# Kernel tuning notes

Hardware: AMD Instinct MI355X
Metric: run time of the kernel (lower is better)

Reference implementation:

```python
"""Hybrid post-norm (DeepNorm) decoder layer with adaLN conditioning.

Sub-layer 1 (token mixing): differential attention (NoPE, causal) and a chunkwise mLSTM
matrix memory run in parallel on the same adaLN-modulated input. Each branch is projected
to D_MODEL, the branches are merged by per-channel sigmoid gates, and a single output
projection follows.
Sub-layer 2 (channel mixing): PEER product-key retrieval over N_KEYS^2 single-neuron experts.
Each sub-layer: h = LN(x)*(1+scale)+shift ; x <- LN_affine(ALPHA*x + gate*sublayer(h)).

Inputs:  x (BATCH, SEQ, D_MODEL), c (BATCH, D_MODEL), plus the parameters in setup_inputs().
Output:  (BATCH, SEQ, D_MODEL)
"""
import math
import jax, jax.numpy as jnp
from jax import lax
import numpy as np

D_MODEL = 1024
BATCH = 32
SEQ = 2048
DEPTH = 1

DA_HEADS = 8
DA_DK = 64
DA_DV = 2 * DA_DK
Q_BLOCK = 128
ML_HEADS = 4
ML_DK = 128
ML_DV = 256
ML_CHUNK = 128
CONV_K = 4
PEER_HEADS = 8
PEER_TOPK = 16
N_KEYS = 128
N_EXPERTS = N_KEYS * N_KEYS
PEER_DKEY = 128
PEER_CHUNK = 128

DA_QK_W = DA_HEADS * 2 * DA_DK
DA_V_W = DA_HEADS * DA_DV
ML_QK_W = ML_HEADS * ML_DK
ML_V_W = ML_HEADS * ML_DV
IN_SIZES = (DA_QK_W, DA_QK_W, DA_V_W, ML_QK_W, ML_QK_W, ML_V_W, ML_V_W,
            ML_HEADS, ML_HEADS, D_MODEL, D_MODEL)
IN_W = sum(IN_SIZES)

ALPHA = (2 * DEPTH) ** 0.25
BETA = (8 * DEPTH) ** -0.25
LN_EPS = 1e-5


def _split_cols(z, sizes):
    idx = np.cumsum(np.array(sizes))[:-1].tolist()
    return jnp.split(z, idx, axis=-1)


def _layer_norm(x):
    xf = x.astype(jnp.float32)
    mu = jnp.mean(xf, axis=-1, keepdims=True)
    var = jnp.mean(jnp.square(xf - mu), axis=-1, keepdims=True)
    return ((xf - mu) * lax.rsqrt(var + LN_EPS)).astype(x.dtype)


def _rms_norm(x, g):
    xf = x.astype(jnp.float32)
    y = xf * lax.rsqrt(jnp.mean(jnp.square(xf), axis=-1, keepdims=True) + LN_EPS)
    return y * g.astype(jnp.float32)


def _causal_depthwise_conv(x, w, b):
    C = x.shape[-1]
    y = lax.conv_general_dilated(x, w[:, None, :].astype(x.dtype), window_strides=(1,),
                                 padding=[(CONV_K - 1, 0)],
                                 dimension_numbers=('NWC', 'WIO', 'NWC'),
                                 feature_group_count=C)
    return y + b


def _diff_attention(q, k, v, lam, subln_g, lambda_init):
    dtype = v.dtype
    q = jnp.transpose(q, (0, 2, 3, 1, 4))
    k = jnp.transpose(k, (0, 2, 3, 1, 4))
    v = jnp.transpose(v, (0, 2, 1, 3)).astype(jnp.float32)
    S = q.shape[3]
    lamf = lam.astype(jnp.float32)
    lam_val = (jnp.exp(jnp.sum(lamf[0] * lamf[1])) - jnp.exp(jnp.sum(lamf[2] * lamf[3]))
               + lambda_init)
    scale = DA_DK ** -0.5
    outs = []
    for blk in range(S // Q_BLOCK):
        q0 = blk * Q_BLOCK
        kend = q0 + Q_BLOCK
        qb = q[:, :, :, q0:kend]
        kb = k[:, :, :, :kend]
        s = jnp.einsum('bhmqd,bhmkd->bhmqk', qb, kb).astype(jnp.float32) * scale
        mask = jnp.arange(kend)[None, :] <= (q0 + jnp.arange(Q_BLOCK))[:, None]
        p = jax.nn.softmax(jnp.where(mask, s, -jnp.inf), axis=-1)
        a = p[:, :, 0] - lam_val * p[:, :, 1]
        outs.append(jnp.einsum('bhqk,bhkd->bhqd', a, v[:, :, :kend]))
    o = jnp.concatenate(outs, axis=2)
    o = _rms_norm(o, subln_g) * (1.0 - lambda_init)
    B = o.shape[0]
    return jnp.transpose(o, (0, 2, 1, 3)).reshape(B, S, DA_HEADS * DA_DV).astype(dtype)


def _mlstm(q, k, v, i_pre, f_pre, norm_g):
    dtype = v.dtype
    B, S, H, _ = q.shape
    L = ML_CHUNK
    NC = S // L
    q = q.astype(jnp.float32)
    k = k.astype(jnp.float32) * (ML_DK ** -0.5)
    v = v.astype(jnp.float32)
    ig = i_pre.astype(jnp.float32)
    lf = jax.nn.log_sigmoid(f_pre.astype(jnp.float32))

    def to_chunks(t):
        return jnp.transpose(t.reshape(B, NC, L, H, t.shape[-1]), (1, 0, 3, 2, 4))

    def g_chunks(t):
        return jnp.transpose(t.reshape(B, NC, L, H), (1, 0, 3, 2))

    causal = jnp.tril(jnp.ones((L, L), dtype=bool))

    def step(carry, inp):
        C, n, m = carry
        qc, kc, vc, ic, fc = inp
        b = jnp.cumsum(fc, axis=-1)
        Dm = b[..., :, None] - b[..., None, :] + ic[..., None, :]
        Dm = jnp.where(causal, Dm, -jnp.inf)
        m_inter = b + m[..., None]
        m_t = jnp.maximum(m_inter, jnp.max(Dm, axis=-1))
        W = jnp.exp(Dm - m_t[..., None])
        P = W * jnp.einsum('bhtd,bhsd->bhts', qc, kc)
        inter = jnp.exp(m_inter - m_t)
        num = (jnp.einsum('bhts,bhsv->bhtv', P, vc)
               + inter[..., None] * jnp.einsum('bhvd,bhtd->bhtv', C, qc))
        nq = jnp.sum(P, axis=-1) + inter * jnp.einsum('bhd,bhtd->bht', n, qc)
        h = num / jnp.maximum(jnp.abs(nq), jnp.exp(-m_t))[..., None]
        m_new = m_t[..., -1]
        decay = jnp.exp(b[..., -1] + m - m_new)
        w_s = jnp.exp(b[..., -1:] - b + ic - m_new[..., None])
        C_new = decay[..., None, None] * C + jnp.einsum('bhsv,bhsd->bhvd', vc * w_s[..., None], kc)
        n_new = decay[..., None] * n + jnp.einsum('bhs,bhsd->bhd', w_s, kc)
        return (C_new, n_new, m_new), h

    init = (jnp.zeros((B, H, ML_DV, ML_DK), jnp.float32),
            jnp.zeros((B, H, ML_DK), jnp.float32),
            jnp.zeros((B, H), jnp.float32))
    _, hs = lax.scan(step, init, (to_chunks(q), to_chunks(k), to_chunks(v), g_chunks(ig), g_chunks(lf)))
    h = jnp.transpose(hs, (1, 0, 3, 2, 4)).reshape(B, S, H, ML_DV)
    h = _rms_norm(h, norm_g.reshape(H, ML_DV))
    return h.reshape(B, S, H * ML_DV).astype(dtype)


def _peer(h, w_q, sub_keys, u_tab, v_tab):
    B, S, D = h.shape
    T = B * S
    ht = h.reshape(T, D)
    q = (ht @ w_q).reshape(T, PEER_HEADS, 2, PEER_DKEY // 2)
    s = jnp.einsum('thpd,pnd->thpn', q, sub_keys).astype(jnp.float32)
    sv, si = lax.top_k(s, PEER_TOPK)
    cand = (sv[:, :, 0, :, None] + sv[:, :, 1, None, :]).reshape(T, PEER_HEADS, PEER_TOPK * PEER_TOPK)
    cv, ci = lax.top_k(cand, PEER_TOPK)
    i1 = jnp.take_along_axis(si[:, :, 0], ci // PEER_TOPK, axis=-1)
    i2 = jnp.take_along_axis(si[:, :, 1], ci % PEER_TOPK, axis=-1)
    eidx = i1 * N_KEYS + i2
    g = jax.nn.softmax(cv, axis=-1)
    nch = T // PEER_CHUNK

    def expert_block(args):
        hc, ec, gc = args
        uc = u_tab[ec]
        act = jax.nn.gelu(jnp.einsum('cd,chkd->chk', hc, uc), approximate=False)
        vc = v_tab[ec]
        return jnp.einsum('chk,chkd->cd', (gc * act).astype(hc.dtype), vc)

    out = lax.map(expert_block, (ht.reshape(nch, PEER_CHUNK, D),
                                 eidx.reshape(nch, PEER_CHUNK, PEER_HEADS, PEER_TOPK),
                                 g.reshape(nch, PEER_CHUNK, PEER_HEADS, PEER_TOPK)))
    return out.reshape(B, S, D)


def setup_inputs(seed: int = 0) -> dict:
    key = jax.random.key(seed)
    ks = jax.random.split(key, 26)
    f32 = jnp.float32
    nrm = lambda k, shape, s: jax.random.normal(k, shape, f32) * s
    gain = lambda k, shape: 1.0 + 0.02 * jax.random.normal(k, shape, f32)
    b_if = jnp.stack([0.1 * jax.random.normal(ks[4], (DEPTH, ML_HEADS), f32),
                      jnp.linspace(3.0, 6.0, ML_HEADS, dtype=f32)[None, :]
                      + 0.1 * jax.random.normal(ks[5], (DEPTH, ML_HEADS), f32)], axis=1)
    return {
        "x": nrm(ks[0], (BATCH, SEQ, D_MODEL), 1.0),
        "c": nrm(ks[1], (BATCH, D_MODEL), 1.0),
        "w_ada": nrm(ks[2], (DEPTH, D_MODEL, 6 * D_MODEL), 0.5 * D_MODEL ** -0.5),
        "b_ada": nrm(ks[3], (DEPTH, 6 * D_MODEL), 0.02),
        "w_in": nrm(ks[6], (DEPTH, D_MODEL, IN_W), D_MODEL ** -0.5),
        "b_if": b_if,
        "conv_w": nrm(ks[7], (DEPTH, CONV_K, 2 * ML_QK_W), CONV_K ** -0.5),
        "conv_b": nrm(ks[8], (DEPTH, 2 * ML_QK_W), 0.02),
        "da_lambda": nrm(ks[9], (DEPTH, 4, DA_DK), 0.1),
        "da_subln_g": gain(ks[10], (DEPTH, DA_DV)),
        "ml_norm_g": gain(ks[11], (DEPTH, ML_V_W)),
        "w_br_attn": nrm(ks[12], (DEPTH, DA_V_W, D_MODEL), BETA * DA_V_W ** -0.5),
        "w_br_mlstm": nrm(ks[13], (DEPTH, ML_V_W, D_MODEL), BETA * ML_V_W ** -0.5),
        "w_out": nrm(ks[14], (DEPTH, D_MODEL, D_MODEL), BETA * D_MODEL ** -0.5),
        "ln1_g": gain(ks[15], (DEPTH, D_MODEL)),
        "ln1_b": nrm(ks[16], (DEPTH, D_MODEL), 0.02),
        "peer_wq": nrm(ks[17], (DEPTH, D_MODEL, PEER_HEADS * PEER_DKEY), D_MODEL ** -0.5),
        "peer_keys": nrm(ks[18], (DEPTH, 2, N_KEYS, PEER_DKEY // 2), (PEER_DKEY // 2) ** -0.5),
        "peer_u": nrm(ks[19], (DEPTH, N_EXPERTS, D_MODEL), D_MODEL ** -0.5),
        "peer_v": nrm(ks[20], (DEPTH, N_EXPERTS, D_MODEL), BETA * PEER_HEADS ** -0.5),
        "ln2_g": gain(ks[21], (DEPTH, D_MODEL)),
        "ln2_b": nrm(ks[22], (DEPTH, D_MODEL), 0.02),
    }


def reference(x, c, w_ada, b_ada, w_in, b_if, conv_w, conv_b, da_lambda, da_subln_g,
              ml_norm_g, w_br_attn, w_br_mlstm, w_out, ln1_g, ln1_b, peer_wq, peer_keys,
              peer_u, peer_v, ln2_g, ln2_b):
    B, S, D = x.shape
    for l in range(DEPTH):
        mod = jax.nn.silu(c) @ w_ada[l] + b_ada[l]
        sh1, sc1, gt1, sh2, sc2, gt2 = jnp.split(mod[:, None, :], 6, axis=-1)

        h = _layer_norm(x) * (1.0 + sc1) + sh1
        z = h @ w_in[l]
        (da_q, da_k, da_v, ml_q, ml_k, ml_v, ml_o, ml_i, ml_f,
         g_attn, g_ml) = _split_cols(z, IN_SIZES)
        qk = jax.nn.silu(_causal_depthwise_conv(jnp.concatenate([ml_q, ml_k], axis=-1),
                                                conv_w[l], conv_b[l]))
        ml_q, ml_k = jnp.split(qk, 2, axis=-1)
        lambda_init = 0.8 - 0.6 * math.exp(-0.3 * l)
        ya = _diff_attention(da_q.reshape(B, S, DA_HEADS, 2, DA_DK),
                             da_k.reshape(B, S, DA_HEADS, 2, DA_DK),
                             da_v.reshape(B, S, DA_HEADS, DA_DV),
                             da_lambda[l], da_subln_g[l], lambda_init)
        ym = _mlstm(ml_q.reshape(B, S, ML_HEADS, ML_DK),
                    ml_k.reshape(B, S, ML_HEADS, ML_DK),
                    ml_v.reshape(B, S, ML_HEADS, ML_DV),
                    ml_i + b_if[l, 0], ml_f + b_if[l, 1], ml_norm_g[l])
        ym = ym * jax.nn.sigmoid(ml_o)
        y = (jax.nn.sigmoid(g_attn) * (ya @ w_br_attn[l])
             + jax.nn.sigmoid(g_ml) * (ym @ w_br_mlstm[l]))
        x = _layer_norm(ALPHA * x + gt1 * (y @ w_out[l])) * ln1_g[l] + ln1_b[l]

        h = _layer_norm(x) * (1.0 + sc2) + sh2
        yf = _peer(h, peer_wq[l], peer_keys[l], peer_u[l], peer_v[l])
        x = _layer_norm(ALPHA * x + gt2 * yf) * ln2_g[l] + ln2_b[l]
    return x
```

## Files before the change

### kernel.hip

```cpp
#include <hip/hip_runtime.h>
#include <hip/hip_bf16.h>
#include <cstdio>
#include <cstdint>
#include <cmath>

#define LAS __attribute__((address_space(3)))
#define GAS __attribute__((address_space(1)))
typedef unsigned short bf16_t;
typedef short bf16x8 __attribute__((ext_vector_type(8)));
typedef short s16x4 __attribute__((ext_vector_type(4)));
typedef float f32x2 __attribute__((ext_vector_type(2)));
typedef float f32x4 __attribute__((ext_vector_type(4)));
typedef float f32x16 __attribute__((ext_vector_type(16)));
typedef unsigned u32x2 __attribute__((ext_vector_type(2)));
typedef unsigned u32x4 __attribute__((ext_vector_type(4)));
typedef __bf16 bf16x2_t __attribute__((ext_vector_type(2)));
#define DI __device__ __forceinline__

constexpr int BATCH = 32, SEQ = 2048, DM = 1024, TOK = BATCH * SEQ;
constexpr int NZ = 6144;
constexpr int ZC_Q = 0, ZC_K = 1024, ZC_V = 2048, ZC_MQ = 3072, ZC_MK = 3584, ZC_MV = 4096, ZC_MO = 5120;
constexpr int NGATE = 2048;
constexpr int NIN = 8192;
constexpr int IN_W = 8200;
constexpr int MODW = 6 * DM;
constexpr float LN_EPS = 1e-5f;
constexpr float ALPHA_RES = 1.189207115002721f;
constexpr float LAMBDA_INIT = 0.2f;
constexpr float QSCALE = 0.125f * 1.4426950408889634f;
constexpr int NEXP = 16384;

constexpr size_t MiB = 1u << 20;
constexpr size_t WS_CTL = 0, CTL_ZERO_BYTES = 2 * MiB;
constexpr size_t WS_MOD = 1 * MiB;
constexpr size_t WS_GIF = 3 * MiB;
constexpr size_t WS_WIN = 6 * MiB;
constexpr size_t WS_WA = 22 * MiB, WS_WM = 24 * MiB, WS_WOUT = 26 * MiB, WS_WQ = 28 * MiB;
constexpr size_t WS_U = 30 * MiB, WS_V = 62 * MiB;
constexpr size_t WS_SU = 2 * MiB, WS_SV = 2 * MiB + 65536, WS_SH = 2 * MiB + 131072, WS_CS = 2 * MiB + 393216;
constexpr size_t WS_H2Q = 96 * MiB, WS_SELE = 160 * MiB, WS_SELG = 176 * MiB;
constexpr size_t WS_H1 = 96 * MiB;
constexpr size_t WS_Z = 224 * MiB;
constexpr size_t WS_R = WS_Z, WS_X1 = WS_Z + 256 * MiB, WS_H2 = WS_Z + 512 * MiB, WS_QP = WS_Z + 640 * MiB;
constexpr size_t WS_PART = WS_R, WS_COEF = WS_H2;
constexpr size_t WS_END = 992 * MiB;
constexpr int CW_BAR = 4096;
constexpr int CW_QUEUE = 16384;

DI unsigned pk2(float lo, float hi) { f32x2 v = {lo, hi}; bf16x2_t b = __builtin_convertvector(v, bf16x2_t); return __builtin_bit_cast(unsigned, b); }
DI float bf_lo(unsigned u) { return __uint_as_float(u << 16); }
DI float bf_hi(unsigned u) { return __uint_as_float(u & 0xffff0000u); }
DI float bf2f(bf16_t h) { return __uint_as_float(((unsigned)h) << 16); }
DI float wave_sum(float v) {
#pragma unroll
    for (int o = 1; o < 64; o <<= 1) v += __shfl_xor(v, o);
    return v;
}
DI float sigmoidf_(float x) { return 1.0f / (1.0f + __expf(-x)); }
DI float siluf_(float x) { return x / (1.0f + __expf(-x)); }
DI int crow(int r, int hi) { return (r & 3) + 8 * (r >> 2) + 4 * hi; }
#define MFMA32(a, b, c) __builtin_amdgcn_mfma_f32_32x32x16_bf16((a), (b), (c), 0, 0, 0)
DI bf16x8 pack_step(const f32x16& x, int s) {
    u32x4 p;
    p[0] = pk2(x[8 * s + 0], x[8 * s + 1]); p[1] = pk2(x[8 * s + 2], x[8 * s + 3]); p[2] = pk2(x[8 * s + 4], x[8 * s + 5]); p[3] = pk2(x[8 * s + 6], x[8 * s + 7]);
    return __builtin_bit_cast(bf16x8, p);
}
DI unsigned off_b(unsigned row, unsigned ch) { return 256u * row + 16u * (ch ^ (((row & 3) << 2) | ((row >> 2) & 3))); }
DI unsigned row_read_addr(unsigned lane, unsigned rt, unsigned s) { return off_b(32 * rt + (lane & 31), 2 * s + (lane >> 5)); }
DI unsigned tr_read_addr(unsigned lane, unsigned c, unsigned ks, unsigned t) {
    const unsigned h = lane >> 5, blk = (lane >> 4) & 1, q = (lane & 15) >> 2, p = lane & 3;
    return off_b(16 * ks + 8 * h + 4 * t + q, 4 * c + 2 * blk + (p >> 1)) + 8 * (p & 1);
}
DI unsigned tr_base(unsigned lane, unsigned t) { const unsigned h = lane >> 5, blk = (lane >> 4) & 1, q = (lane & 15) >> 2, p = lane & 3, cl = 2 * blk + (p >> 1);
    return 256u * (8 * h + 4 * t + q) + 16u * (cl ^ (2 * h + t)) + 8u * (p & 1); }
#define OPAQUE(x) asm volatile("" : "+v"(x))
typedef short v4i16_t __attribute__((ext_vector_type(4)));
DI s16x4 tr_read(const LAS unsigned char* p) { return __builtin_bit_cast(s16x4, __builtin_amdgcn_ds_read_tr16_b64_v4i16((LAS v4i16_t*)p)); }
DI bf16x8 cat8(s16x4 lo, s16x4 hi) { return __builtin_shufflevector(lo, hi, 0, 1, 2, 3, 4, 5, 6, 7); }
namespace pg8 {
#define PG8_LAS __attribute__((address_space(3)))
typedef unsigned short bf16_t;
typedef short bf16x8 __attribute__((ext_vector_type(8)));
typedef float f32x4 __attribute__((ext_vector_type(4)));
typedef unsigned u32x4 __attribute__((ext_vector_type(4)));
constexpr int BM = 256, BK = 64, HALF = 128, HTB = HALF * BK * 2  , STAGE_BYTES = 8 * HTB, NXCD = 8, WGM = 8;

__host__ __device__ __forceinline__ int lds_byte(int r, int c) { const int st = (r >> 4) * 2 + (c >> 5), rr = r & 15, cc = c & 31, ob = rr * 64 + cc * 2; return st * 1024 + (ob ^ (((ob >> 9) & 1) << 5)); }
__host__ __device__ __forceinline__ void stage_rc(int b, int& R, int& C) { const int st = b / 1024, sb = b % 1024, swz = sb ^ (((sb >> 9) & 1) << 5); R = (st >> 1) * 16 + swz / 64; C = (st & 1) * 32 + (swz % 64) / 2; }
__host__ __device__ __forceinline__ int perm32(int rho) { const int n = rho >> 4, i = rho & 15; return 8 * (i >> 2) + 4 * n + (i & 3); }

struct Unit { int pm, pn; };
struct Gemm { const bf16_t* A; const bf16_t* Bt; int M, N, K, lda, ldb; };

struct StaticOrder {
    int nM, nN, nwg, G, c;
    __host__ __device__ void init(int M, int N, int G_, int c_) { nM = M / BM; nN = N / BM; nwg = nM * nN; G = G_; c = c_; }
    __host__ __device__ bool next(int i, Unit& u) const {
        const long L = (long)i * G + c; if (L >= nwg) return false;
        int wgid = (int)L; { const int q = nwg / NXCD, r = nwg % NXCD, xcd = wgid % NXCD, off = wgid / NXCD; wgid = (xcd < r ? xcd * (q + 1) : r * (q + 1) + (xcd - r) * q) + off; }
        const int nig = WGM * nN, gid = wgid / nig, fm = gid * WGM, gsz = (nM - fm) < WGM ? (nM - fm) : WGM;
        u.pm = fm + ((wgid % nig) % gsz); u.pn = (wgid % nig) / gsz; return true;
    }
    __device__ __forceinline__ void a_ready(const Unit&) const {}
    __device__ __forceinline__ void done(const Unit&) const {}
};

template <class Epi, class Sched, bool ALIGN_EPI = false, bool SP2 = false>
__device__ __forceinline__ void gemm_phase(PG8_LAS unsigned char* lds, const Gemm g, const Sched& S, const Epi& E) {
    const int tid = threadIdx.x, wid = __builtin_amdgcn_readfirstlane(tid >> 6), lane = tid & 63, wr = wid >> 2, wc = wid & 3, fr = lane & 15, fq = lane >> 4;
    const int K = g.K, nt = K / BK;
    unsigned voffA[2], voffB[2];
#pragma unroll
    for (int i = 0; i < 2; ++i) { int R, C; stage_rc(tid * 16 + i * 8192, R, C); const int Rb = Epi::PERM ? ((R & ~31) + perm32(R & 31)) : R;
        voffA[i] = (unsigned)(R * g.lda + C) * 2u; voffB[i] = (unsigned)(Rb * g.ldb + C) * 2u; }
    const size_t kstep = (size_t)(BK * 2);
    const size_t hstepA = (size_t)HALF * g.lda * 2, hstepB = (size_t)HALF * g.ldb * 2;
    const size_t tstepA = 2 * hstepA, tstepB = 2 * hstepB;
    const unsigned ldsw = (unsigned)wid * 1024u;
    const int aoff = lds_byte(wr * 64 + fr, fq * 8), boff = lds_byte(wc * 32 + fr, fq * 8);
#define PG8_SA(b, h) (((b) * 2 + (h)) * HTB)
#define PG8_SB(b, h) ((4 + (b) * 2 + (h)) * HTB)
#define PG8_STAGE(bufoff, gbase, voff) do { _Pragma("unroll") for (int _i = 0; _i < 2; ++_i) \
        __builtin_amdgcn_global_load_lds((const unsigned*)((const char*)(gbase) + (voff)[_i]), (PG8_LAS unsigned*)(lds + (bufoff) + ldsw + _i * 8192), 16, 0, 0); } while (0)
#define PG8_LDA(dst, b, h) do { _Pragma("unroll") for (int m = 0; m < 4; ++m) _Pragma("unroll") for (int k = 0; k < 2; ++k) dst[m][k] = *(const PG8_LAS bf16x8*)(lds + PG8_SA(b, h) + aoff + m * 2048 + k * 1024); } while (0)
#define PG8_LDB(dst, b, h) do { _Pragma("unroll") for (int n = 0; n < 2; ++n) _Pragma("unroll") for (int k = 0; k < 2; ++k) dst[n][k] = *(const PG8_LAS bf16x8*)(lds + PG8_SB(b, h) + boff + n * 2048 + k * 1024); } while (0)
#define PG8_MMA(ai, bj, At, Bt) do { __builtin_amdgcn_s_setprio(1); _Pragma("unroll") for (int m = 0; m < 4; ++m) _Pragma("unroll") for (int n = 0; n < 2; ++n) _Pragma("unroll") for (int k = 0; k < 2; ++k) \
        acc[ai][bj][m][n] = __builtin_amdgcn_mfma_f32_16x16x32_bf16(Bt[n][k], At[m][k], acc[ai][bj][m][n], 0, 0, 0); __builtin_amdgcn_s_setprio(0); } while (0)
#define PG8_WAIT_V(n) asm volatile("s_waitcnt vmcnt(" #n ")" ::: "memory")
#define PG8_WAIT_L(n) asm volatile("s_waitcnt lgkmcnt(" #n ")" ::: "memory")
#define PG8_BAR __builtin_amdgcn_s_barrier()
#define PG8_SCHED __builtin_amdgcn_sched_barrier(0)
    Unit cur, nxt; int ui = 0;
    if (!S.next(0, cur)) return;
    f32x4 acc[2][2][4][2];
#pragma unroll
    for (int a = 0; a < 2; ++a)
#pragma unroll
        for (int b = 0; b < 2; ++b)
#pragma unroll
            for (int m = 0; m < 4; ++m)
#pragma unroll
                for (int n = 0; n < 2; ++n) acc[a][b][m][n] = (f32x4){0.f, 0.f, 0.f, 0.f};
    bf16x8 At[4][2], B0[2][2], B1[2][2];
    const char* cA = (const char*)g.A + (size_t)cur.pm * tstepA; const char* cB = (const char*)g.Bt + (size_t)cur.pn * tstepB;
    S.a_ready(cur);
    if constexpr (SP2) {
        PG8_STAGE(PG8_SB(0, 0), cB, voffB); PG8_STAGE(PG8_SB(0, 1), cB + hstepB, voffB); PG8_STAGE(PG8_SA(0, 0), cA, voffA); PG8_STAGE(PG8_SA(0, 1), cA + hstepA, voffA);
        if (wr == 1) PG8_BAR;
        PG8_WAIT_V(2); PG8_BAR;
        PG8_STAGE(PG8_SB(1, 0), cB + kstep, voffB); PG8_STAGE(PG8_SA(1, 0), cA + kstep, voffA); PG8_STAGE(PG8_SB(1, 1), cB + hstepB + kstep, voffB);
        PG8_WAIT_V(6); PG8_BAR;
    } else {
        PG8_STAGE(PG8_SB(0, 0), cB, voffB); PG8_STAGE(PG8_SA(0, 0), cA, voffA); PG8_STAGE(PG8_SB(0, 1), cB + hstepB, voffB); PG8_STAGE(PG8_SA(0, 1), cA + hstepA, voffA);
        if (wr == 1) PG8_BAR;
        PG8_WAIT_V(4); PG8_BAR;
        PG8_STAGE(PG8_SB(1, 0), cB + kstep, voffB); PG8_STAGE(PG8_SA(1, 0), cA + kstep, voffA); PG8_STAGE(PG8_SB(1, 1), cB + hstepB + kstep, voffB);
        PG8_WAIT_V(6); PG8_BAR;
    }
    for (;;) {
        const bool has_next = S.next(ui + 1, nxt);
        const char* nA = has_next ? (const char*)g.A + (size_t)nxt.pm * tstepA : cA; const char* nB = has_next ? (const char*)g.Bt + (size_t)nxt.pn * tstepB : cB;
        for (int t = 0; t < nt; t += 2) {
            const bool last = (t == nt - 2);
            const char* a1 = cA + (size_t)(t + 1) * kstep;
            const char* a2 = last ? nA : cA + (size_t)(t + 2) * kstep; const char* b2 = last ? nB : cB + (size_t)(t + 2) * kstep;
            const char* a3 = a2 + kstep; const char* b3 = b2 + kstep;
            if (last && has_next) S.a_ready(nxt);
            if constexpr (SP2) {
            PG8_LDB(B0, 0, 0); PG8_LDB(B1, 0, 1); PG8_SCHED; PG8_LDA(At, 0, 0); PG8_STAGE(PG8_SA(1, 1), a1 + hstepA, voffA);
            PG8_WAIT_V(8); PG8_WAIT_L(0); PG8_BAR; PG8_MMA(0, 0, At, B0); PG8_MMA(0, 1, At, B1); PG8_BAR; PG8_SCHED;
            PG8_LDA(At, 0, 1); PG8_STAGE(PG8_SB(0, 0), b2, voffB); PG8_STAGE(PG8_SB(0, 1), b2 + hstepB, voffB); PG8_STAGE(PG8_SA(0, 0), a2, voffA);
            PG8_WAIT_V(8); PG8_WAIT_L(0); PG8_BAR; PG8_MMA(1, 0, At, B0); PG8_MMA(1, 1, At, B1); PG8_BAR; PG8_SCHED;
            PG8_LDB(B0, 1, 0); PG8_LDB(B1, 1, 1); PG8_SCHED; PG8_LDA(At, 1, 0); PG8_STAGE(PG8_SA(0, 1), a2 + hstepA, voffA);
            PG8_WAIT_V(8); PG8_WAIT_L(0); PG8_BAR; PG8_MMA(0, 0, At, B0); PG8_MMA(0, 1, At, B1); PG8_BAR; PG8_SCHED;
            PG8_LDA(At, 1, 1); PG8_STAGE(PG8_SB(1, 0), b3, voffB); PG8_STAGE(PG8_SB(1, 1), b3 + hstepB, voffB); PG8_STAGE(PG8_SA(1, 0), a3, voffA);
            PG8_WAIT_V(8); PG8_WAIT_L(0); PG8_BAR; PG8_MMA(1, 0, At, B0); PG8_MMA(1, 1, At, B1); PG8_BAR; PG8_SCHED;
            } else {
            PG8_LDB(B0, 0, 0); PG8_SCHED; PG8_LDA(At, 0, 0); PG8_STAGE(PG8_SA(1, 1), a1 + hstepA, voffA);
            PG8_WAIT_L(8); PG8_BAR; PG8_WAIT_L(0); PG8_MMA(0, 0, At, B0); PG8_BAR; PG8_SCHED;
            PG8_LDB(B1, 0, 1); PG8_STAGE(PG8_SB(0, 0), b2, voffB);
            PG8_BAR; PG8_WAIT_L(0); PG8_MMA(0, 1, At, B1); PG8_BAR;
            PG8_LDA(At, 0, 1); PG8_STAGE(PG8_SA(0, 0), a2, voffA);
            PG8_BAR; PG8_WAIT_L(0); PG8_MMA(1, 0, At, B0); PG8_BAR; PG8_SCHED;
            PG8_STAGE(PG8_SB(0, 1), b2 + hstepB, voffB);
            PG8_WAIT_V(6); PG8_BAR; PG8_MMA(1, 1, At, B1); PG8_BAR;
            PG8_LDB(B0, 1, 0); PG8_SCHED; PG8_LDA(At, 1, 0); PG8_STAGE(PG8_SA(0, 1), a2 + hstepA, voffA);
            PG8_WAIT_L(8); PG8_BAR; PG8_WAIT_L(0); PG8_MMA(0, 0, At, B0); PG8_BAR; PG8_SCHED;
            PG8_LDB(B1, 1, 1); PG8_STAGE(PG8_SB(1, 0), b3, voffB);
            PG8_BAR; PG8_WAIT_L(0); PG8_MMA(0, 1, At, B1); PG8_BAR;
            PG8_LDA(At, 1, 1); PG8_STAGE(PG8_SA(1, 0), a3, voffA);
            PG8_BAR; PG8_WAIT_L(0); PG8_MMA(1, 0, At, B0); PG8_BAR; PG8_SCHED;
            PG8_STAGE(PG8_SB(1, 1), b3 + hstepB, voffB);
            PG8_WAIT_V(6); PG8_BAR; PG8_MMA(1, 1, At, B1); PG8_BAR;
            }
        }
        if constexpr (ALIGN_EPI) { if (wr == 0) PG8_BAR; }
        if constexpr (!Epi::AFTER_DRAIN) { E(acc, cur, wr, wc, fr, fq); S.done(cur); }
        if (!has_next) break;
#pragma unroll
        for (int a = 0; a < 2; ++a)
#pragma unroll
            for (int b = 0; b < 2; ++b)
#pragma unroll
                for (int m = 0; m < 4; ++m)
#pragma unroll
                    for (int n = 0; n < 2; ++n) acc[a][b][m][n] = (f32x4){0.f, 0.f, 0.f, 0.f};
        cur = nxt; cA = nA; cB = nB; ++ui;
        if constexpr (ALIGN_EPI) { if (wr == 1) PG8_BAR; }
    }
    PG8_WAIT_V(0);
    if constexpr (!ALIGN_EPI) { if (wr == 0) PG8_BAR; }
    PG8_BAR;
    if constexpr (Epi::AFTER_DRAIN) { E.fused(acc, cur, wr, wc, fr, fq, lds, wid, lane); S.done(cur); }
#undef PG8_SA
#undef PG8_SB
#undef PG8_STAGE
#undef PG8_LDA
#undef PG8_LDB
#undef PG8_MMA
#undef PG8_WAIT_V
#undef PG8_WAIT_L
#undef PG8_BAR
#undef PG8_SCHED
}
}
namespace pg8 {
struct EpiZ {
    static constexpr bool PERM = true, AFTER_DRAIN = false;
    bf16_t* Z; bf16_t* G;
    __device__ __forceinline__ void operator()(const f32x4 (&acc)[2][2][4][2], const Unit& u, int wr, int wc, int fr, int fq) const {
        const int row0 = u.pm * BM + wr * 64 + fr, colt = u.pn * BM; const bool gate = colt >= NZ;
        bf16_t* base = gate ? G : Z; const int ld = gate ? NGATE : NZ; const int col0 = (gate ? colt - NZ : colt) + wc * 32 + 8 * fq;
#pragma unroll
        for (int ai = 0; ai < 2; ++ai)
#pragma unroll
            for (int m = 0; m < 4; ++m) { bf16_t* rowp = base + (size_t)(row0 + ai * HALF + m * 16) * ld + col0;
#pragma unroll
                for (int bj = 0; bj < 2; ++bj) { f32x4 v0 = acc[ai][bj][m][0], v1 = acc[ai][bj][m][1];
                    if (gate) {
#pragma unroll
                        for (int e = 0; e < 4; ++e) { v0[e] = sigmoidf_(v0[e]); v1[e] = sigmoidf_(v1[e]); } }
                    ::u32x4 w; w.x = pk2(v0[0], v0[1]); w.y = pk2(v0[2], v0[3]); w.z = pk2(v1[0], v1[1]); w.w = pk2(v1[2], v1[3]);
                    *(::u32x4*)(rowp + bj * HALF) = w; } }
    }
};
template <bool FIRST> struct EpiGate {
    static constexpr bool PERM = true, AFTER_DRAIN = false;
    const bf16_t* G; bf16_t* Y;
    __device__ __forceinline__ void operator()(const f32x4 (&acc)[2][2][4][2], const Unit& u, int wr, int wc, int fr, int fq) const {
        const int row0 = u.pm * BM + wr * 64 + fr, col0 = u.pn * BM + wc * 32 + 8 * fq;
#pragma unroll
        for (int ai = 0; ai < 2; ++ai)
#pragma unroll
            for (int m = 0; m < 4; ++m) { const size_t row = (size_t)(row0 + ai * HALF + m * 16);
#pragma unroll
                for (int bj = 0; bj < 2; ++bj) { const f32x4 v0 = acc[ai][bj][m][0], v1 = acc[ai][bj][m][1];
                    const ::u32x4 g = *(const ::u32x4*)(G + row * NGATE + col0 + bj * HALF);
                    float o[8] = { bf_lo(g.x) * v0[0], bf_hi(g.x) * v0[1], bf_lo(g.y) * v0[2], bf_hi(g.y) * v0[3], bf_lo(g.z) * v1[0], bf_hi(g.z) * v1[1], bf_lo(g.w) * v1[2], bf_hi(g.w) * v1[3] };
                    bf16_t* yp = Y + row * DM + col0 + bj * HALF;
                    if (!FIRST) { const ::u32x4 y = *(const ::u32x4*)yp;
                        o[0] += bf_lo(y.x); o[1] += bf_hi(y.x); o[2] += bf_lo(y.y); o[3] += bf_hi(y.y); o[4] += bf_lo(y.z); o[5] += bf_hi(y.z); o[6] += bf_lo(y.w); o[7] += bf_hi(y.w); }
                    ::u32x4 w; w.x = pk2(o[0], o[1]); w.y = pk2(o[2], o[3]); w.z = pk2(o[4], o[5]); w.w = pk2(o[6], o[7]);
                    *(::u32x4*)yp = w; } }
    }
};
struct EpiR {
    static constexpr bool PERM = true, AFTER_DRAIN = false;
    const float* X; const float* MOD; float* R;
    __device__ __forceinline__ void operator()(const f32x4 (&acc)[2][2][4][2], const Unit& u, int wr, int wc, int fr, int fq) const {
        const int row0 = u.pm * BM + wr * 64 + fr, col0 = u.pn * BM + wc * 32 + 8 * fq;
        const float* gt = MOD + (size_t)((u.pm * BM) / SEQ) * MODW + 2 * DM;
        f32x4 g[2][2];
#pragma unroll
        for (int bj = 0; bj < 2; ++bj) { g[bj][0] = *(const f32x4*)(gt + col0 + bj * HALF); g[bj][1] = *(const f32x4*)(gt + col0 + bj * HALF + 4); }
#pragma unroll
        for (int ai = 0; ai < 2; ++ai)
#pragma unroll
            for (int m = 0; m < 4; ++m) { const size_t off = (size_t)(row0 + ai * HALF + m * 16) * DM + col0;
#pragma unroll
                for (int bj = 0; bj < 2; ++bj) {
                    const f32x4 x0 = *(const f32x4*)(X + off + bj * HALF), x1 = *(const f32x4*)(X + off + bj * HALF + 4);
                    *(f32x4*)(R + off + bj * HALF) = x0 * ALPHA_RES + g[bj][0] * acc[ai][bj][m][0];
                    *(f32x4*)(R + off + bj * HALF + 4) = x1 * ALPHA_RES + g[bj][1] * acc[ai][bj][m][1]; } }
    }
};
struct EpiStore {
    static constexpr bool PERM = true, AFTER_DRAIN = false;
    bf16_t* O;
    __device__ __forceinline__ void operator()(const f32x4 (&acc)[2][2][4][2], const Unit& u, int wr, int wc, int fr, int fq) const {
        const int row0 = u.pm * BM + wr * 64 + fr, col0 = u.pn * BM + wc * 32 + 8 * fq;
#pragma unroll
        for (int ai = 0; ai < 2; ++ai)
#pragma unroll
            for (int m = 0; m < 4; ++m) { bf16_t* rowp = O + (size_t)(row0 + ai * HALF + m * 16) * DM + col0;
#pragma unroll
                for (int bj = 0; bj < 2; ++bj) { const f32x4 v0 = acc[ai][bj][m][0], v1 = acc[ai][bj][m][1];
                    ::u32x4 w; w.x = pk2(v0[0], v0[1]); w.y = pk2(v0[2], v0[3]); w.z = pk2(v1[0], v1[1]); w.w = pk2(v1[2], v1[3]);
                    *(::u32x4*)(rowp + bj * HALF) = w; } }
    }
};
}
namespace datt {
constexpr int KROW = 144;
constexpr int LDS_K = 0, LDS_V = 64 * KROW, LDS_ST = LDS_V + 64 * 256, STROW = 272, ST_WAVE = 32 * STROW, LDS_BYTES = LDS_ST + 8 * ST_WAVE;
DI unsigned vrow(unsigned key) { return (key & ~12u) | ((key & 4u) << 1) | ((key & 8u) >> 1); }

DI void attn_unit(LAS unsigned char* lds, bf16_t* Z, const float* lam, const float* subln_g, int b, int h, int qb) {
    const int tid = threadIdx.x, lane = tid & 63, r32 = lane & 31, hi = lane >> 5; const int wid = __builtin_amdgcn_readfirstlane(tid >> 6);
    const size_t rowbase = (size_t)b * SEQ;
    const int q_first = qb * 256 + wid * 32, q_me = q_first + r32;
    float lam_val;
    { const float p1 = lam[lane] * lam[64 + lane], p2 = lam[128 + lane] * lam[192 + lane]; lam_val = __expf(wave_sum(p1)) - __expf(wave_sum(p2)) + LAMBDA_INIT; }
    const int NT = 4 * (qb + 1);
    const int k_key = tid >> 3, k_ch = tid & 7;
    const int v_key0 = tid >> 4, v_ch = tid & 15;
    const unsigned tb0 = LDS_V + tr_base(lane, 0), tb1 = LDS_V + tr_base(lane, 1); unsigned q64 = ((lane & 15) >> 2) << 6;
    const unsigned kb = LDS_K + r32 * KROW + hi * 16;
#pragma unroll
    for (int m = 0; m < 2; ++m) {
        bf16x8 qf[4];
        { const bf16_t* qp = Z + (rowbase + q_me) * NZ + ZC_Q + h * 128 + m * 64 + 8 * hi;
#pragma unroll
          for (int s = 0; s < 4; ++s) qf[s] = *(const bf16x8*)(qp + 16 * s); }
        const bf16_t* ksrc = Z + (rowbase + k_key) * NZ + ZC_K + h * 128 + m * 64 + k_ch * 8;
        const bf16_t* vsrc = Z + (rowbase + v_key0) * NZ + ZC_V + h * 128 + v_ch * 8;
        f32x16 O[4];
#pragma unroll
        for (int c = 0; c < 4; ++c)
#pragma unroll
            for (int r = 0; r < 16; ++r) O[c][r] = 0.f;
        float mrun = -1e30f, lrun = 0.f;
        u32x4 pk_ = *(const u32x4*)ksrc, pv0 = *(const u32x4*)vsrc, pv1 = *(const u32x4*)(vsrc + (size_t)32 * NZ);
        for (int kt = 0; kt < NT; ++kt) {
            __syncthreads();
            *(LAS u32x4*)(lds + LDS_K + k_key * KROW + k_ch * 16) = pk_;
            *(LAS u32x4*)(lds + LDS_V + off_b(vrow(v_key0), v_ch)) = pv0;
            *(LAS u32x4*)(lds + LDS_V + off_b(vrow(v_key0 + 32), v_ch)) = pv1;
            __syncthreads();
            if (kt + 1 < NT) { const size_t o = (size_t)(kt + 1) * 64 * NZ; pk_ = *(const u32x4*)(ksrc + o); pv0 = *(const u32x4*)(vsrc + o); pv1 = *(const u32x4*)(vsrc + o + (size_t)32 * NZ); }
            if (kt * 64 > q_first + 31) continue;
            f32x16 p[2];
#pragma unroll
            for (int hf = 0; hf < 2; ++hf) {
#pragma unroll
                for (int r = 0; r < 16; ++r) p[hf][r] = 0.f;
#pragma unroll
                for (int s = 0; s < 4; ++s) { const bf16x8 a = *(const LAS bf16x8*)(lds + kb + 32 * hf * KROW + s * 32); p[hf] = MFMA32(a, qf[s], p[hf]); }
            }
            if (kt * 64 + 63 > q_first) {
#pragma unroll
                for (int hf = 0; hf < 2; ++hf)
#pragma unroll
                    for (int r = 0; r < 16; ++r) { const int key = kt * 64 + 32 * hf + crow(r, hi); if (key > q_me) p[hf][r] = -1e30f; }
            }
            float mx = p[0][0];
#pragma unroll
            for (int r = 1; r < 16; ++r) mx = fmaxf(mx, p[0][r]);
#pragma unroll
            for (int r = 0; r < 16; ++r) mx = fmaxf(mx, p[1][r]);
            mx = fmaxf(mx, __shfl_xor(mx, 32));
            const float mnew = fmaxf(mrun, mx), alpha = __builtin_amdgcn_exp2f(mrun - mnew); mrun = mnew;
            float ls = 0.f;
#pragma unroll
            for (int hf = 0; hf < 2; ++hf)
#pragma unroll
                for (int r = 0; r < 16; ++r) { const float e = __builtin_amdgcn_exp2f(p[hf][r] - mnew); p[hf][r] = e; ls += e; }
            lrun = lrun * alpha + ls;
#pragma unroll
            for (int c = 0; c < 4; ++c)
#pragma unroll
                for (int r = 0; r < 16; ++r) O[c][r] *= alpha;
            bf16x8 pf[4];
            pf[0] = pack_step(p[0], 0); pf[1] = pack_step(p[0], 1); pf[2] = pack_step(p[1], 0); pf[3] = pack_step(p[1], 1);
#pragma unroll
            for (int c = 0; c < 4; ++c) { OPAQUE(q64); const unsigned cx = (64u * c) ^ q64;
#pragma unroll
                for (int ks = 0; ks < 4; ++ks) {
                    const s16x4 lo = tr_read(lds + tb0 + cx + 4096 * ks), hi4 = tr_read(lds + tb1 + cx + 4096 * ks);
                    O[c] = MFMA32(cat8(lo, hi4), pf[ks], O[c]);
                } }
        }
        const float ltot = lrun + __shfl_xor(lrun, 32), inv = 1.0f / ltot;
        if (m == 0) {
            LAS unsigned char* stg = lds + LDS_ST + wid * ST_WAVE;
#pragma unroll
            for (int c = 0; c < 4; ++c)
#pragma unroll
                for (int g4 = 0; g4 < 4; ++g4) { const int dv0 = 32 * c + 8 * g4 + 4 * hi;
                    u32x2 w; w.x = pk2(O[c][4 * g4] * inv, O[c][4 * g4 + 1] * inv); w.y = pk2(O[c][4 * g4 + 2] * inv, O[c][4 * g4 + 3] * inv);
                    *(LAS u32x2*)(stg + r32 * STROW + dv0 * 2) = w; }
        } else {
            const float li = lam_val * inv;
            float ss = 0.f;
            LAS unsigned char* stg = lds + LDS_ST + wid * ST_WAVE;
#pragma unroll
            for (int c = 0; c < 4; ++c)
#pragma unroll
                for (int g4 = 0; g4 < 4; ++g4) { const int dv0 = 32 * c + 8 * g4 + 4 * hi; const u32x2 k2 = *(const LAS u32x2*)(stg + r32 * STROW + dv0 * 2);
                    O[c][4 * g4] = bf_lo(k2.x) - li * O[c][4 * g4]; O[c][4 * g4 + 1] = bf_hi(k2.x) - li * O[c][4 * g4 + 1]; O[c][4 * g4 + 2] = bf_lo(k2.y) - li * O[c][4 * g4 + 2]; O[c][4 * g4 + 3] = bf_hi(k2.y) - li * O[c][4 * g4 + 3];
                    ss += (O[c][4 * g4] * O[c][4 * g4] + O[c][4 * g4 + 1] * O[c][4 * g4 + 1]) + (O[c][4 * g4 + 2] * O[c][4 * g4 + 2] + O[c][4 * g4 + 3] * O[c][4 * g4 + 3]); }
            ss += __shfl_xor(ss, 32);
            const float rstd = rsqrtf(ss * (1.0f / 128.0f) + LN_EPS) * (1.0f - LAMBDA_INIT);
#pragma unroll
            for (int c = 0; c < 4; ++c)
#pragma unroll
                for (int g4 = 0; g4 < 4; ++g4) { const int dv0 = 32 * c + 8 * g4 + 4 * hi; const f32x4 gg = *(const f32x4*)(subln_g + dv0);
                    u32x2 w; w.x = pk2(O[c][4 * g4] * rstd * gg[0], O[c][4 * g4 + 1] * rstd * gg[1]); w.y = pk2(O[c][4 * g4 + 2] * rstd * gg[2], O[c][4 * g4 + 3] * rstd * gg[3]);
                    *(LAS u32x2*)(stg + r32 * STROW + dv0 * 2) = w; }
        }
    }
    LAS unsigned char* stg = lds + LDS_ST + wid * ST_WAVE;
    asm volatile("s_waitcnt lgkmcnt(0)" ::: "memory");
    bf16_t* obase = Z + (rowbase + q_first) * NZ + ZC_Q + h * 128;
#pragma unroll
    for (int i = 0; i < 8; ++i) { const int idx = lane + 64 * i, row = idx >> 4, ch = idx & 15;
        const u32x4 v = *(const LAS u32x4*)(stg + row * STROW + ch * 16); *(u32x4*)(obase + (size_t)row * NZ + ch * 8) = v; }
}
}
namespace mls {
constexpr int QI = 0, KI = 32768, VI = 65536, SC = 131072;
constexpr int F_IG = 0, F_LF = 128, F_A = 256, F_M = 384, F_INTER = 512, F_EMT = 640, F_W = 768, F_DEN = 896, F_N = 1024, F_MISC = 1152,
              F_NQ2P = 1280, F_NQ1P = 1792, F_NP = 2304, F_RSQ = 2816, F_END = 3840;
constexpr int LDS_BYTES = SC + F_END * 4;
static_assert(LDS_BYTES <= 147456, "mLSTM LDS");

DI float scan_add(float x, int lane) {
#pragma unroll
    for (int o = 1; o < 64; o <<= 1) { const float y = __shfl_up(x, o); if (lane >= o) x += y; }
    return x;
}
DI float scan_max(float x, int lane) {
#pragma unroll
    for (int o = 1; o < 64; o <<= 1) { const float y = __shfl_up(x, o); if (lane >= o) x = fmaxf(x, y); }
    return x;
}
DI float log_sigmoid(float x) { return fminf(x, 0.f) - __logf(1.0f + __expf(-fabsf(x))); }

DI void mlstm_unit(LAS unsigned char* lds, bf16_t* Z, const float* GIF, const float* conv_w, const float* conv_b, const float* norm_g, int b, int hd) {
    const int tid = threadIdx.x, lane = tid & 63; const int wid = __builtin_amdgcn_readfirstlane(tid >> 6);
    LAS float* sc = (LAS float*)(lds + SC);
#define MLS_LV unsigned L_ = lane; OPAQUE(L_); const unsigned r32 = L_ & 31, hi = L_ >> 5, rowb = 256u * r32, f16 = (((r32 & 3) << 2) | ((r32 >> 2) & 3)) << 4, q64 = ((L_ & 15) >> 2) << 6; (void)rowb; (void)f16; (void)q64; (void)hi
    f32x16 CT[4];
#pragma unroll
    for (int i = 0; i < 4; ++i)
#pragma unroll
        for (int r = 0; r < 16; ++r) CT[i][r] = 0.f;
    float m_prev = 0.f;
    if (tid < 128) sc[F_N + tid] = 0.f;
    const int img = wid >> 2, vc = wid & 3;
    const int st_i = wid >> 1, st_j0 = 2 * (wid & 1);

    for (int c = 0; c < 16; ++c) {
        const size_t t0 = (size_t)b * SEQ + (size_t)c * 128;
        __syncthreads();
        {
            int tq = tid; OPAQUE(tq);
            const int c_mat = tq >> 8, c_ch = tq & 15, c_rg = (tq >> 4) & 15;
            const int chan0 = c_mat * 512 + hd * 128 + c_ch * 8;
            const float kscale = c_mat ? 0.08838834764831845f : 1.0f;
            float cw[4][8], cb[8];
            { const float* cwp = conv_w + chan0; const float* cbp = conv_b + chan0; asm volatile("" : "+v"(cwp), "+v"(cbp));
#pragma unroll
              for (int j = 0; j < 4; ++j) { const f32x4 a = *(const f32x4*)(cwp + j * 1024), c4 = *(const f32x4*)(cwp + j * 1024 + 4);
                cw[j][0] = a[0]; cw[j][1] = a[1]; cw[j][2] = a[2]; cw[j][3] = a[3]; cw[j][4] = c4[0]; cw[j][5] = c4[1]; cw[j][6] = c4[2]; cw[j][7] = c4[3]; }
              const f32x4 a = *(const f32x4*)cbp, c4 = *(const f32x4*)(cbp + 4); cb[0] = a[0]; cb[1] = a[1]; cb[2] = a[2]; cb[3] = a[3]; cb[4] = c4[0]; cb[5] = c4[1]; cb[6] = c4[2]; cb[7] = c4[3]; }
            const bf16_t* src = Z + (t0 + c_rg * 8) * NZ + (c_mat ? ZC_MK : ZC_MQ) + hd * 128 + c_ch * 8;
            float win[3][8];
#pragma unroll
            for (int j = 0; j < 3; ++j) {
                const int lp = c * 128 + c_rg * 8 - 3 + j;
                u32x4 raw = {0u, 0u, 0u, 0u};
                if (lp >= 0) raw = *(const u32x4*)(src + (ptrdiff_t)(j - 3) * NZ);
                win[j][0] = bf_lo(raw.x); win[j][1] = bf_hi(raw.x); win[j][2] = bf_lo(raw.y); win[j][3] = bf_hi(raw.y); win[j][4] = bf_lo(raw.z); win[j][5] = bf_hi(raw.z); win[j][6] = bf_lo(raw.w); win[j][7] = bf_hi(raw.w);
            }
#pragma unroll 2
            for (int i = 0; i < 8; ++i) {
                const u32x4 raw = *(const u32x4*)(src + (size_t)i * NZ);
                float cur[8] = { bf_lo(raw.x), bf_hi(raw.x), bf_lo(raw.y), bf_hi(raw.y), bf_lo(raw.z), bf_hi(raw.z), bf_lo(raw.w), bf_hi(raw.w) };
                float o[8];
#pragma unroll
                for (int e = 0; e < 8; ++e) { const float y = cb[e] + cw[0][e] * win[0][e] + cw[1][e] * win[1][e] + cw[2][e] * win[2][e] + cw[3][e] * cur[e]; o[e] = siluf_(y) * kscale; }
#pragma unroll
                for (int e = 0; e < 8; ++e) { win[0][e] = win[1][e]; win[1][e] = win[2][e]; win[2][e] = cur[e]; }
                u32x4 w; w.x = pk2(o[0], o[1]); w.y = pk2(o[2], o[3]); w.z = pk2(o[4], o[5]); w.w = pk2(o[6], o[7]);
                *(LAS u32x4*)(lds + (c_mat ? KI : QI) + off_b(c_rg * 8 + i, c_ch)) = w;
            }
        }
        { int tq = tid; OPAQUE(tq);
#pragma unroll
        for (int i = 0; i < 8; ++i) { const int idx = tq + 512 * i, row = idx >> 5, ch32 = idx & 31;
            const u32x4 raw = *(const u32x4*)(Z + (t0 + row) * NZ + ZC_MV + hd * 256 + ch32 * 8);
            *(LAS u32x4*)(lds + VI + (ch32 >> 4) * 32768 + off_b(row, ch32 & 15)) = raw; } }
        if (tid < 128) { const float* g = GIF + (t0 + tid) * 8; sc[F_IG + tid] = g[hd]; sc[F_LF + tid] = log_sigmoid(g[4 + hd]);
            if (c > 0) sc[F_N + tid] = sc[F_MISC + 1] * sc[F_N + tid] + (sc[F_NP + tid] + sc[F_NP + 128 + tid]) + (sc[F_NP + 256 + tid] + sc[F_NP + 384 + tid]); }
        __syncthreads();
        if (wid == 0) {
            const float ig0 = sc[F_IG + 2 * lane], ig1 = sc[F_IG + 2 * lane + 1], lf0 = sc[F_LF + 2 * lane], lf1 = sc[F_LF + 2 * lane + 1];
            const float s2 = lf0 + lf1, incl = scan_add(s2, lane), excl = incl - s2;
            const float b0 = excl + lf0, b1 = incl, a0 = ig0 - b0, a1 = ig1 - b1;
            const float im = scan_max(fmaxf(a0, a1), lane); float em = __shfl_up(im, 1); if (lane == 0) em = -3.0e38f;
            const float cm0 = fmaxf(em, a0), cm1 = im;
            const float M0 = fmaxf(m_prev, cm0), M1 = fmaxf(m_prev, cm1);
            const float ML = __shfl(M1, 63), bL = __shfl(b1, 63);
            sc[F_A + 2 * lane] = a0; sc[F_A + 2 * lane + 1] = a1; sc[F_M + 2 * lane] = M0; sc[F_M + 2 * lane + 1] = M1;
            sc[F_INTER + 2 * lane] = __expf(m_prev - M0); sc[F_INTER + 2 * lane + 1] = __expf(m_prev - M1);
            sc[F_EMT + 2 * lane] = __expf(-(b0 + M0)); sc[F_EMT + 2 * lane + 1] = __expf(-(b1 + M1));
            sc[F_W + 2 * lane] = __expf(a0 - ML); sc[F_W + 2 * lane + 1] = __expf(a1 - ML);
            if (lane == 0) sc[F_MISC + 0] = __expf(m_prev - ML);
            m_prev = bL + ML;
        }
        f32x16 sT[2];
#pragma unroll
        for (int jj = 0; jj < 2; ++jj) {
#pragma unroll
            for (int r = 0; r < 16; ++r) sT[jj][r] = 0.f;
            const int j = st_j0 + jj;
            if (j <= st_i) { MLS_LV; const unsigned fh = (16u * hi) ^ f16;
#pragma unroll
                for (int ks = 0; ks < 8; ++ks) { const unsigned xo = rowb + ((32u * ks) ^ fh);
                    const bf16x8 a = *(const LAS bf16x8*)(lds + KI + 8192 * j + xo), q = *(const LAS bf16x8*)(lds + QI + 8192 * st_i + xo);
                    sT[jj] = MFMA32(a, q, sT[jj]); }
            }
        }
        __syncthreads();
        u32x2 pp[2][4];
        { MLS_LV; const int t = 32 * st_i + r32; const float Mt = sc[F_M + t]; const unsigned ab = SC + 4 * F_A + 128 * st_j0 + 16 * hi;
#pragma unroll
          for (int jj = 0; jj < 2; ++jj) { const int j = st_j0 + jj;
#pragma unroll
            for (int g4 = 0; g4 < 4; ++g4) { const int s0 = 32 * j + 8 * g4 + 4 * hi; float pv[4];
#pragma unroll
                for (int e = 0; e < 4; ++e) { const int s = s0 + e; pv[e] = (s <= t) ? __expf(*(const LAS float*)(lds + ab + 4 * (32 * jj + 8 * g4 + e)) - Mt) * sT[jj][4 * g4 + e] : 0.f; }
                pp[jj][g4].x = pk2(pv[0], pv[1]); pp[jj][g4].y = pk2(pv[2], pv[3]); } } }
        f32x16 acc[4];
#pragma unroll
        for (int ti = 0; ti < 4; ++ti)
#pragma unroll
            for (int r = 0; r < 16; ++r) acc[ti][r] = 0.f;
        if (c > 0) {
#pragma unroll
            for (int dt = 0; dt < 4; ++dt)
#pragma unroll
                for (int s2 = 0; s2 < 2; ++s2) { const bf16x8 bfr = pack_step(CT[dt], s2); MLS_LV;
                    const unsigned a0 = QI + rowb + 8 * hi + ((64u * dt + 32u * s2) ^ f16), a1 = QI + rowb + 8 * hi + ((64u * dt + 32u * s2 + 16u) ^ f16);
#pragma unroll
                    for (int ti = 0; ti < 4; ++ti) {
                        const s16x4 lo = *(const LAS s16x4*)(lds + a0 + 8192 * ti), hi4 = *(const LAS s16x4*)(lds + a1 + 8192 * ti);
                        acc[ti] = MFMA32(cat8(lo, hi4), bfr, acc[ti]); }
                    __builtin_amdgcn_sched_barrier(0); }
        }
        { int tq = tid; OPAQUE(tq); const int t = tq & 127, part = tq >> 7; float d = 0.f;
#pragma unroll
          for (int cc = 0; cc < 4; ++cc) { const int ch = 4 * part + cc; const u32x4 raw = *(const LAS u32x4*)(lds + QI + off_b(t, ch)); const LAS float* nn = sc + F_N + 8 * ch;
              d += bf_lo(raw.x) * nn[0] + bf_hi(raw.x) * nn[1] + bf_lo(raw.y) * nn[2] + bf_hi(raw.y) * nn[3] + bf_lo(raw.z) * nn[4] + bf_hi(raw.z) * nn[5] + bf_lo(raw.w) * nn[6] + bf_hi(raw.w) * nn[7]; }
          sc[F_NQ2P + part * 128 + t] = d; }
        __syncthreads();
        { MLS_LV; const unsigned ib = SC + 4 * F_INTER + 16 * hi;
#pragma unroll
          for (int ti = 0; ti < 4; ++ti)
#pragma unroll
            for (int r = 0; r < 16; ++r) acc[ti][r] *= *(const LAS float*)(lds + ib + 4 * (32 * ti + (r & 3) + 8 * (r >> 2))); }
        { MLS_LV;
#pragma unroll
          for (int jj = 0; jj < 2; ++jj) { const int j = st_j0 + jj;
#pragma unroll
            for (int g4 = 0; g4 < 4; ++g4) *(LAS u32x2*)(lds + QI + 8192 * st_i + rowb + 8 * hi + ((64u * j + 16u * g4) ^ f16)) = pp[jj][g4]; } }
        { int tq = tid; OPAQUE(tq);
#pragma unroll
        for (int i = 0; i < 4; ++i) { const int idx = tq + 512 * i, row = idx >> 4, ch = idx & 15; LAS u32x4* p = (LAS u32x4*)(lds + KI + off_b(row, ch)); const u32x4 raw = *p; const float w = sc[F_W + row];
            u32x4 o; o.x = pk2(bf_lo(raw.x) * w, bf_hi(raw.x) * w); o.y = pk2(bf_lo(raw.y) * w, bf_hi(raw.y) * w); o.z = pk2(bf_lo(raw.z) * w, bf_hi(raw.z) * w); o.w = pk2(bf_lo(raw.w) * w, bf_hi(raw.w) * w); *p = o; } }
        __syncthreads();
        { const float decay = sc[F_MISC + 0];
#pragma unroll
          for (int dt = 0; dt < 4; ++dt)
#pragma unroll
            for (int r = 0; r < 16; ++r) CT[dt][r] *= decay; }
#pragma unroll
        for (int ks = 0; ks < 8; ++ks) {
            MLS_LV;
            const unsigned tbv0 = VI + img * 32768 + tr_base(L_, 0) + ((64u * vc) ^ q64), tbv1 = VI + img * 32768 + tr_base(L_, 1) + ((64u * vc) ^ q64);
            const unsigned tbk0 = KI + tr_base(L_, 0), tbk1 = KI + tr_base(L_, 1);
            const bf16x8 bv = cat8(tr_read(lds + tbv0 + 4096 * ks), tr_read(lds + tbv1 + 4096 * ks));
            const unsigned xo = QI + rowb + ((32u * ks) ^ ((16u * hi) ^ f16));
#pragma unroll
            for (int ti = 0; ti < 4; ++ti) if (ks < 2 * (ti + 1)) { const bf16x8 a = *(const LAS bf16x8*)(lds + xo + 8192 * ti); acc[ti] = MFMA32(a, bv, acc[ti]); }
#pragma unroll
            for (int dt = 0; dt < 4; ++dt) { const unsigned cx = (64u * dt) ^ q64; const bf16x8 a = cat8(tr_read(lds + tbk0 + 4096 * ks + cx), tr_read(lds + tbk1 + 4096 * ks + cx)); CT[dt] = MFMA32(a, bv, CT[dt]); }
            __builtin_amdgcn_sched_barrier(0);
        }
        { int tq = tid; OPAQUE(tq); const int t = tq & 127, part = tq >> 7; float d = 0.f;
#pragma unroll
          for (int cc = 0; cc < 4; ++cc) { const u32x4 raw = *(const LAS u32x4*)(lds + QI + off_b(t, 4 * part + cc));
              d += (bf_lo(raw.x) + bf_hi(raw.x)) + (bf_lo(raw.y) + bf_hi(raw.y)) + (bf_lo(raw.z) + bf_hi(raw.z)) + (bf_lo(raw.w) + bf_hi(raw.w)); }
          sc[F_NQ1P + part * 128 + t] = d;
          float nn = 0.f;
          for (int s = 32 * part; s < 32 * part + 32; ++s) nn += bf2f(*(const LAS bf16_t*)(lds + KI + off_b(s, t >> 3) + (t & 7) * 2));
          sc[F_NP + part * 128 + t] = nn;
          if (tid == 0) sc[F_MISC + 1] = sc[F_MISC + 0]; }
        __syncthreads();
        if (tid < 128) { const float nq1 = (sc[F_NQ1P + tid] + sc[F_NQ1P + 128 + tid]) + (sc[F_NQ1P + 256 + tid] + sc[F_NQ1P + 384 + tid]);
            const float nq2 = (sc[F_NQ2P + tid] + sc[F_NQ2P + 128 + tid]) + (sc[F_NQ2P + 256 + tid] + sc[F_NQ2P + 384 + tid]);
            sc[F_DEN + tid] = 1.0f / fmaxf(fabsf(nq1 + sc[F_INTER + tid] * nq2), sc[F_EMT + tid]); }
        __syncthreads();
        { MLS_LV; const unsigned db = SC + 4 * F_DEN + 16 * hi, hb = VI + 2048 * hi + (32 * wid + r32) * 2, qb = SC + 4 * (F_RSQ + wid * 128) + 16 * hi;
#pragma unroll
          for (int ti = 0; ti < 4; ++ti)
#pragma unroll
            for (int r = 0; r < 16; ++r) { const int tt = 32 * ti + (r & 3) + 8 * (r >> 2); const float x = acc[ti][r] * *(const LAS float*)(lds + db + 4 * tt);
                *(LAS bf16_t*)(lds + hb + 512 * tt) = (bf16_t)(pk2(x, 0.f) & 0xffffu);
                float q = x * x; q += __shfl_xor(q, 1); q += __shfl_xor(q, 2); q += __shfl_xor(q, 4); q += __shfl_xor(q, 8); q += __shfl_xor(q, 16);
                if (r32 == 0) *(LAS float*)(lds + qb + 4 * tt) = q; } }
        __syncthreads();
        { int tq = tid; OPAQUE(tq);
#pragma unroll 2
        for (int i = 0; i < 8; ++i) { const int idx = tq + 512 * i, row = idx >> 5, ch = idx & 31;
            float ssq = 0.f;
#pragma unroll
            for (int w = 0; w < 8; ++w) ssq += sc[F_RSQ + w * 128 + row];
            const float rstd = rsqrtf(ssq * (1.0f / 256.0f) + LN_EPS);
            const u32x4 hraw = *(const LAS u32x4*)(lds + VI + row * 512 + ch * 16);
            bf16_t* gp = Z + (t0 + row) * NZ + hd * 256 + ch * 8;
            const u32x4 oraw = *(const u32x4*)(gp + ZC_MO);
            const f32x4 g0 = *(const f32x4*)(norm_g + hd * 256 + ch * 8), g1 = *(const f32x4*)(norm_g + hd * 256 + ch * 8 + 4);
            u32x4 o;
            o.x = pk2(bf_lo(hraw.x) * rstd * g0[0] * sigmoidf_(bf_lo(oraw.x)), bf_hi(hraw.x) * rstd * g0[1] * sigmoidf_(bf_hi(oraw.x)));
            o.y = pk2(bf_lo(hraw.y) * rstd * g0[2] * sigmoidf_(bf_lo(oraw.y)), bf_hi(hraw.y) * rstd * g0[3] * sigmoidf_(bf_hi(oraw.y)));
            o.z = pk2(bf_lo(hraw.z) * rstd * g1[0] * sigmoidf_(bf_lo(oraw.z)), bf_hi(hraw.z) * rstd * g1[1] * sigmoidf_(bf_hi(oraw.z)));
            o.w = pk2(bf_lo(hraw.w) * rstd * g1[2] * sigmoidf_(bf_lo(oraw.w)), bf_hi(hraw.w) * rstd * g1[3] * sigmoidf_(bf_hi(oraw.w)));
            *(u32x4*)(gp + ZC_MV) = o; } }
    }
    __syncthreads();
}
#undef MLS_LV
}
namespace peer {
constexpr int KROW = 144;
constexpr int L_KEYS = 0, L_IDX = 2 * 128 * KROW, LDS_BYTES = L_IDX + 512 * 32;
DI unsigned ordf(float f) { const unsigned u = __float_as_uint(f); return u ^ ((unsigned)((int)u >> 31) | 0x80000000u); }
DI float deord(unsigned k) { return __uint_as_float(k ^ ((~(unsigned)((int)k >> 31)) | 0x80000000u)); }
DI void ins16(unsigned (&L)[16], unsigned v) {
#pragma unroll
    for (int j = 0; j < 16; ++j) { const unsigned t = L[j] > v ? L[j] : v; v = L[j] > v ? v : L[j]; L[j] = t; }
}
DI float gelu_erf(float x) { return 0.5f * x * (1.0f + erff(x * 0.7071067811865476f)); }

DI void stage_keys(LAS unsigned char* lds, const float* keys) {
    for (int i = threadIdx.x; i < 2 * 128 * 8; i += 512) { const int row = i >> 3, ch = i & 7; const float* s = keys + row * 64 + ch * 8;
        const f32x4 a = *(const f32x4*)s, b = *(const f32x4*)(s + 4);
        u32x4 w; w.x = pk2(a[0], a[1]); w.y = pk2(a[2], a[3]); w.z = pk2(b[0], b[1]); w.w = pk2(b[2], b[3]);
        *(LAS u32x4*)(lds + L_KEYS + row * KROW + ch * 16) = w; }
}

DI void select_tile(LAS unsigned char* lds, const bf16_t* QP, int tok0, bf16_t* SELE, float* SELG) {
    const int tid = threadIdx.x, lane = tid & 63, r32 = lane & 31, hi = lane >> 5; const int wid = __builtin_amdgcn_readfirstlane(tid >> 6);
    unsigned LA[16], LB[16];
#pragma unroll
    for (int p = 0; p < 2; ++p) {
        unsigned L[16];
#pragma unroll
        for (int i = 0; i < 16; ++i) L[i] = 0u;
        bf16x8 qf[4];
        { const bf16_t* qp = QP + (size_t)(tok0 + r32) * DM + wid * 128 + p * 64 + 8 * hi;
#pragma unroll
          for (int s = 0; s < 4; ++s) qf[s] = *(const bf16x8*)(qp + 16 * s); }
#pragma unroll
        for (int nt = 0; nt < 4; ++nt) {
            f32x16 acc;
#pragma unroll
            for (int r = 0; r < 16; ++r) acc[r] = 0.f;
#pragma unroll
            for (int s = 0; s < 4; ++s) { const bf16x8 a = *(const LAS bf16x8*)(lds + L_KEYS + (p * 128 + 32 * nt + r32) * KROW + (2 * s + hi) * 16); acc = MFMA32(a, qf[s], acc); }
#pragma unroll
            for (int r = 0; r < 16; ++r) ins16(L, (ordf(acc[r]) & ~0x7Fu) | (unsigned)(32 * nt + crow(r, hi)));
        }
        unsigned O[16];
#pragma unroll
        for (int i = 0; i < 16; ++i) O[i] = L[i];
#pragma unroll
        for (int i = 0; i < 16; ++i) ins16(L, (unsigned)__shfl_xor((int)O[i], 32));
#pragma unroll
        for (int i = 0; i < 16; ++i) { if (p == 0) LA[i] = L[i]; else LB[i] = L[i]; }
    }
    unsigned CL[16];
#pragma unroll
    for (int i = 0; i < 16; ++i) CL[i] = 0u;
#pragma unroll
    for (int i = 0; i < 16; ++i) {
        const float sa = deord(LA[i] & ~0x7Fu);
#pragma unroll
        for (int j = 0; j < 16; ++j) if ((i + 1) * (j + 1) <= 16) { const float sb = deord(LB[j] & ~0x7Fu); ins16(CL, (ordf(sa + sb) & ~0xFFu) | (unsigned)(i * 16 + j)); }
    }
    LAS unsigned char* itab = lds + L_IDX + tid * 32;
    { u32x4 wa, wb;
#pragma unroll
      for (int q = 0; q < 4; ++q) { wa[q] = (LA[4 * q] & 0x7Fu) | ((LA[4 * q + 1] & 0x7Fu) << 8) | ((LA[4 * q + 2] & 0x7Fu) << 16) | ((LA[4 * q + 3] & 0x7Fu) << 24);
                                    wb[q] = (LB[4 * q] & 0x7Fu) | ((LB[4 * q + 1] & 0x7Fu) << 8) | ((LB[4 * q + 2] & 0x7Fu) << 16) | ((LB[4 * q + 3] & 0x7Fu) << 24); }
      *(LAS u32x4*)itab = wa; *(LAS u32x4*)(itab + 16) = wb; }
    const float mx = deord(CL[0] & ~0xFFu);
    float ev[16], sum = 0.f;
#pragma unroll
    for (int k = 0; k < 16; ++k) { ev[k] = __expf(deord(CL[k] & ~0xFFu) - mx); sum += ev[k]; }
    const float inv = 1.0f / sum;
    bf16_t* se = SELE + (size_t)(tok0 + r32) * 128 + wid * 16;
    float* sg = SELG + (size_t)(tok0 + r32) * 128 + wid * 16;
#pragma unroll
    for (int k = 0; k < 16; ++k) if ((k >> 3) == hi) { const unsigned code = CL[k] & 0xFFu; const unsigned n1 = itab[code >> 4], n2 = itab[16 + (code & 15u)];
        se[k] = (bf16_t)(n1 * 128u + n2); sg[k] = ev[k] * inv; }
}

DI void u_phase_tile(LAS unsigned char* lds, int tile, int x, const bf16_t* SELE, const unsigned char* H2Q, const unsigned char* U8S, float* PART) {
    const int tid = threadIdx.x, lane = tid & 63, j = lane >> 3, c = lane & 7; const int wid = __builtin_amdgcn_readfirstlane(tid >> 6);
    *(LAS u32x4*)(lds + tid * 16) = *(const u32x4*)(SELE + (size_t)tile * 32 * 128 + tid * 8);
    __syncthreads();
    const unsigned char* Us = U8S + (size_t)x * NEXP * 128 + 16 * c;
#pragma unroll 1
    for (int jt = 0; jt < 4; ++jt) {
        const int tk = wid * 4 + jt; const size_t t = (size_t)tile * 32 + tk;
        const u32x4 hq = *(const u32x4*)(H2Q + t * DM + 128 * x + 16 * c);
        const LAS bf16_t* se = (const LAS bf16_t*)lds + tk * 128 + j;
        u32x4 ur[16];
#pragma unroll
        for (int g = 0; g < 16; ++g) { const unsigned e = se[8 * g]; ur[g] = *(const u32x4*)(Us + (size_t)e * 128); }
        float keep0 = 0.f, keep1 = 0.f;
#pragma unroll
        for (int g = 0; g < 16; ++g) {
            int d = __builtin_amdgcn_sdot4((int)ur[g].x, (int)hq.x, 0, false); d = __builtin_amdgcn_sdot4((int)ur[g].y, (int)hq.y, d, false);
            d = __builtin_amdgcn_sdot4((int)ur[g].z, (int)hq.z, d, false); d = __builtin_amdgcn_sdot4((int)ur[g].w, (int)hq.w, d, false);
            d += __shfl_xor(d, 1); d += __shfl_xor(d, 2); d += __shfl_xor(d, 4);
            if ((g & 7) == c) { if (g < 8) keep0 = (float)d; else keep1 = (float)d; }
        }
        float* pp = PART + t * 1024 + x * 128 + 8 * c + j;
        pp[0] = keep0; pp[64] = keep1;
    }
}
DI void red_token(size_t t, const float* PART, const bf16_t* SELE, const float* SELG, const float* SU, const float* SV, const float* SH, float* COEF, float* CS) {
    const int lane = threadIdx.x & 63; const float sh = SH[t]; float cs = 0.f;
#pragma unroll
    for (int h = 0; h < 2; ++h) { const int k = lane + 64 * h; float s = 0.f;
#pragma unroll
        for (int xx = 0; xx < 8; ++xx) s += PART[t * 1024 + xx * 128 + k];
        const unsigned e = SELE[t * 128 + k];
        const float cf = SELG[t * 128 + k] * gelu_erf(s * SU[e] * sh) * SV[e];
        COEF[t * 128 + k] = cf; cs += cf; }
    cs = wave_sum(cs);
    if (lane == 0) CS[t] = cs;
}
DI void v_phase_tile(LAS unsigned char* lds, int tile, int x, const bf16_t* SELE, const float* COEF, const float* CS, const unsigned char* V8S, float* YF) {
    const int tid = threadIdx.x, lane = tid & 63, j = lane >> 3, c = lane & 7; const int wid = __builtin_amdgcn_readfirstlane(tid >> 6);
    *(LAS u32x4*)(lds + tid * 16) = *(const u32x4*)(SELE + (size_t)tile * 32 * 128 + tid * 8);
    *(LAS u32x4*)(lds + 8192 + tid * 16) = *(const u32x4*)(COEF + (size_t)tile * 32 * 128 + tid * 4);
    *(LAS u32x4*)(lds + 16384 + tid * 16) = *(const u32x4*)(COEF + (size_t)tile * 32 * 128 + 2048 + tid * 4);
    __syncthreads();
    const unsigned char* Vs = V8S + (size_t)x * NEXP * 128 + 16 * c;
#pragma unroll 1
    for (int jt = 0; jt < 4; ++jt) {
        const int tk = wid * 4 + jt; const size_t t = (size_t)tile * 32 + tk;
        const LAS bf16_t* se = (const LAS bf16_t*)lds + tk * 128 + j;
        const LAS float* cf = (const LAS float*)(lds + 8192) + tk * 128 + j;
        u32x4 vr[16];
#pragma unroll
        for (int g = 0; g < 16; ++g) { const unsigned e = se[8 * g]; vr[g] = *(const u32x4*)(Vs + (size_t)e * 128); }
        float acc[16];
#pragma unroll
        for (int i = 0; i < 16; ++i) acc[i] = 0.f;
#pragma unroll
        for (int g = 0; g < 16; ++g) { const float co = cf[8 * g];
#pragma unroll
            for (int i = 0; i < 4; ++i) { const unsigned u = vr[g][i];
                acc[4 * i] += co * (float)(u & 0xffu); acc[4 * i + 1] += co * (float)((u >> 8) & 0xffu); acc[4 * i + 2] += co * (float)((u >> 16) & 0xffu); acc[4 * i + 3] += co * (float)(u >> 24); } }
#pragma unroll
        for (int i = 0; i < 16; ++i) { acc[i] += __shfl_xor(acc[i], 8); acc[i] += __shfl_xor(acc[i], 16); acc[i] += __shfl_xor(acc[i], 32); }
        if (j == 0) { const float off = 128.0f * CS[t]; float* yp = YF + t * DM + 128 * x + 16 * c;
#pragma unroll
            for (int i = 0; i < 4; ++i) { f32x4 o; o[0] = acc[4 * i] - off; o[1] = acc[4 * i + 1] - off; o[2] = acc[4 * i + 2] - off; o[3] = acc[4 * i + 3] - off; *(f32x4*)(yp + 4 * i) = o; } }
    }
}
DI void final_row(size_t m, const float* YF, const float* X1, const float* MOD, const float* ln_g, const float* ln_b, float* OUT) {
    const int lane = threadIdx.x & 63; const int b = (int)(m / SEQ);
    const f32x4* yr = (const f32x4*)(YF + m * DM) + lane; const f32x4* xr = (const f32x4*)(X1 + m * DM) + lane; const f32x4* gt = (const f32x4*)(MOD + (size_t)b * MODW + 5 * DM) + lane;
    f32x4 v[4]; float s = 0.f;
#pragma unroll
    for (int q = 0; q < 4; ++q) { v[q] = xr[64 * q] * ALPHA_RES + gt[64 * q] * yr[64 * q]; s += (v[q].x + v[q].y) + (v[q].z + v[q].w); }
    const float mean = wave_sum(s) * (1.f / DM); float s2 = 0.f;
#pragma unroll
    for (int q = 0; q < 4; ++q) { v[q] = v[q] - mean; s2 += (v[q].x * v[q].x + v[q].y * v[q].y) + (v[q].z * v[q].z + v[q].w * v[q].w); }
    const float rstd = rsqrtf(wave_sum(s2) * (1.f / DM) + LN_EPS);
    f32x4* op = (f32x4*)(OUT + m * DM) + lane;
#pragma unroll
    for (int q = 0; q < 4; ++q) op[64 * q] = v[q] * rstd * ((const f32x4*)ln_g)[lane + 64 * q] + ((const f32x4*)ln_b)[lane + 64 * q];
}
}
constexpr int NWAVES = 8;
#ifndef MK_N_LAUNCHES
#define MK_N_LAUNCHES 1
#endif
constexpr int N_PHASES = 14;
constexpr int RING_BYTES = 147456;
constexpr int MISC_OFF = RING_BYTES;
constexpr int LDS_BYTES = RING_BYTES + 4096;
static_assert(pg8::STAGE_BYTES <= RING_BYTES && datt::LDS_BYTES <= RING_BYTES && mls::LDS_BYTES <= RING_BYTES && peer::LDS_BYTES <= RING_BYTES, "LDS map");

typedef GAS unsigned gu32;
#define RLX_AGENT __ATOMIC_RELAXED, __HIP_MEMORY_SCOPE_AGENT
#define LDS_WAIT() asm volatile("s_waitcnt lgkmcnt(0)" ::: "memory")

#define XB_TMO      128
#define XB_XCNT(j)  (256  + 64 * (j))
#define XB_XSUB(j)  (1280 + 64 * (j))
#define XB_XGEN(j)  (2304 + 64 * (j))
#define XB_TOP      3328
#define XB_TOPGEN   3392
#define XCD_BAR_WORDS 3456
#define XB_SPIN_CAP (1u << 22)
DI unsigned xb_ld(unsigned* p)              { return __hip_atomic_load(p, __ATOMIC_RELAXED, __HIP_MEMORY_SCOPE_AGENT); }
DI unsigned xb_add(unsigned* p, unsigned v) { return __hip_atomic_fetch_add(p, v, __ATOMIC_RELAXED, __HIP_MEMORY_SCOPE_AGENT); }
DI unsigned xb_xcc_id() { return (unsigned)__builtin_amdgcn_s_getreg((3 << 11) | 20) & 0xFu; }
#define XB_SPIN(cond, bar) do { unsigned _sp = 0; while (cond) { __builtin_amdgcn_s_sleep(1); \
    if ((++_sp & 255u) == 0u) { if (xb_ld(&(bar)[XB_TMO])) break; if (_sp > XB_SPIN_CAP) { atomicAdd(&(bar)[XB_TMO], 1u); break; } } } } while (0)
struct XcdBarrier { unsigned* bar; unsigned x; volatile LAS unsigned* st; };
DI XcdBarrier xcd_barrier_post(unsigned* bar, volatile LAS unsigned* st) {
    XcdBarrier b; b.bar = bar; b.x = xb_xcc_id(); b.st = st;
    if (threadIdx.x == 0) st[2] = xb_add(&bar[XB_XCNT(b.x)], 1u);
    return b;
}
DI void xcd_barrier_complete(unsigned* bar, unsigned x, unsigned& nloc, unsigned& nx) {
    const unsigned G = gridDim.x * gridDim.y * gridDim.z;
    unsigned sum, cnt, mine, sp = 0u;
    for (;;) {
        sum = 0u; cnt = 0u; mine = 0u;
#pragma unroll
        for (unsigned j = 0; j < 16; ++j) { const unsigned c = xb_ld(&bar[XB_XCNT(j)]); sum += c; cnt += (c > 0u) ? 1u : 0u; mine = (j == x) ? c : mine; }
        if (sum == G) break;
        __builtin_amdgcn_s_sleep(1);
        if ((++sp & 255u) == 0u) { if (xb_ld(&bar[XB_TMO])) break; if (sp > XB_SPIN_CAP) { atomicAdd(&bar[XB_TMO], 1u); break; } }
    }
    nloc = mine > 0u ? mine : 1u; nx = cnt > 0u ? cnt : 1u;
}
DI void xcd_barrier(const XcdBarrier& b) {
    asm volatile("s_waitcnt vmcnt(0)" ::: "memory");
    __syncthreads();
    if (threadIdx.x == 0) {
        unsigned* bar = b.bar;
        __builtin_amdgcn_s_waitcnt(0);
        unsigned nloc = b.st[0], nx = b.st[1];
        if (nloc == 0u) { xcd_barrier_complete(bar, b.x, nloc, nx); b.st[0] = nloc; b.st[1] = nx; }
        const unsigned old = xb_add(&bar[XB_XSUB(b.x)], 1u);
        const unsigned gen = old / nloc;
        if (old + 1u == (gen + 1u) * nloc) {
            __builtin_amdgcn_fence(__ATOMIC_RELEASE, "agent");
            asm volatile("s_waitcnt vmcnt(0)" ::: "memory");
            const unsigned og = xb_add(&bar[XB_TOP], 1u);
            const unsigned tg = og / nx;
            if (og + 1u == (tg + 1u) * nx) xb_add(&bar[XB_TOPGEN], 1u);
            else XB_SPIN(xb_ld(&bar[XB_TOPGEN]) == tg, bar);
            __builtin_amdgcn_fence(__ATOMIC_ACQUIRE, "agent");
            xb_add(&bar[XB_XGEN(b.x)], 1u);
            asm volatile("s_waitcnt vmcnt(0)" ::: "memory");
        } else {
            XB_SPIN(xb_ld(&bar[XB_XGEN(b.x)]) == gen, bar);
            __builtin_amdgcn_fence(__ATOMIC_ACQUIRE, "agent");
            asm volatile("s_waitcnt vmcnt(0)" ::: "memory");
        }
    }
    __syncthreads();
}

DI void p0_transpose_item(const float* W, int ldw, int col0, bf16_t* WT, int K, int dst_row0, int kb, float scale, LAS float* scr, int lane) {
    const int k0 = 64 * kb;
#pragma unroll 8
    for (int i = 0; i < 32; ++i) { const int kk = 2 * i + (lane >> 5); scr[kk * 33 + (lane & 31)] = W[(size_t)(k0 + kk) * ldw + col0 + (lane & 31)] * scale; }
    LDS_WAIT(); asm volatile("" ::: "memory");
    const int c = lane & 7;
#pragma unroll
    for (int j = 0; j < 4; ++j) { const int n = (lane >> 3) + 8 * j; const LAS float* s = scr + (8 * c) * 33 + n;
        u32x4 o; o.x = pk2(s[0 * 33], s[1 * 33]); o.y = pk2(s[2 * 33], s[3 * 33]); o.z = pk2(s[4 * 33], s[5 * 33]); o.w = pk2(s[6 * 33], s[7 * 33]);
        *(u32x4*)(WT + (size_t)(dst_row0 + n) * K + k0 + 8 * c) = o; }
    LDS_WAIT(); asm volatile("" ::: "memory");
}

struct Args { const float* in[22]; float* out; unsigned char* ws; int ph_lo, ph_hi; };

__global__ void __launch_bounds__(NWAVES * 64, 2) mega_fwd(Args args) {
    extern __shared__ __attribute__((aligned(16))) unsigned char lds_raw[];
    LAS unsigned char* lds = (LAS unsigned char*)lds_raw;
    volatile LAS unsigned* MISC = (volatile LAS unsigned*)(lds + MISC_OFF);
    const int tid = threadIdx.x, lane = tid & 63, wave = __builtin_amdgcn_readfirstlane(tid >> 6);
    const int G = gridDim.x; const int bx = blockIdx.x; const int vcu = (G % 8 == 0) ? (bx % 8) * (G / 8) + bx / 8 : bx;
    const int gw = vcu * NWAVES + wave, NGW = G * NWAVES;
#define ws (args.ws)
#define ctl ((unsigned*)(ws + WS_CTL))
#define x_in (args.in[0])
#define cvec (args.in[1])
#define w_ada (args.in[2])
#define b_ada (args.in[3])
#define w_in (args.in[4])
#define b_if (args.in[5])
#define conv_w (args.in[6])
#define conv_b (args.in[7])
#define da_lambda (args.in[8])
#define da_subln_g (args.in[9])
#define ml_norm_g (args.in[10])
#define w_br_attn (args.in[11])
#define w_br_mlstm (args.in[12])
#define w_out (args.in[13])
#define ln1_g (args.in[14])
#define ln1_b (args.in[15])
#define peer_wq (args.in[16])
#define peer_keys (args.in[17])
#define peer_u (args.in[18])
#define peer_v (args.in[19])
#define ln2_g (args.in[20])
#define ln2_b (args.in[21])
#define MOD ((float*)(ws + WS_MOD))
#define GIF ((float*)(ws + WS_GIF))
#define WIN ((bf16_t*)(ws + WS_WIN))
#define WA ((bf16_t*)(ws + WS_WA))
#define WM ((bf16_t*)(ws + WS_WM))
#define WOUT ((bf16_t*)(ws + WS_WOUT))
#define WQ ((bf16_t*)(ws + WS_WQ))
#define UT8 ((unsigned char*)(ws + WS_U))
#define VT8 ((unsigned char*)(ws + WS_V))
#define SUS ((float*)(ws + WS_SU))
#define SVS ((float*)(ws + WS_SV))
#define SHS ((float*)(ws + WS_SH))
#define CSS ((float*)(ws + WS_CS))
#define H2Q ((unsigned char*)(ws + WS_H2Q))
#define SELE ((bf16_t*)(ws + WS_SELE))
#define SELG ((float*)(ws + WS_SELG))
#define PART ((float*)(ws + WS_PART))
#define COEF ((float*)(ws + WS_COEF))
#define H1 ((bf16_t*)(ws + WS_H1))
#define Z ((bf16_t*)(ws + WS_Z))
#define R ((float*)(ws + WS_R))
#define X1 ((float*)(ws + WS_X1))
#define H2 ((bf16_t*)(ws + WS_H2))
#define QP ((bf16_t*)(ws + WS_QP))
#define GATES ((bf16_t*)args.out)

    for (int u = tid; u < (LDS_BYTES - MISC_OFF) / 4; u += NWAVES * 64) MISC[u] = 0u;
    __syncthreads();
    XcdBarrier bar; bar.bar = ctl + CW_BAR; bar.x = 0; bar.st = nullptr;
    if (MK_N_LAUNCHES != N_PHASES) bar = xcd_barrier_post(ctl + CW_BAR, MISC + 8);
    const int lo = args.ph_lo, hi = args.ph_hi;
#ifndef PH_MASK
#define PH_MASK 0x3fff
#endif
#define IN(k) (((PH_MASK >> (k)) & 1) && lo <= (k) && (k) < hi)
#define SEAM(k) do { if (IN(k) && IN((k) + 1)) xcd_barrier(bar); } while (0)

    if (IN(0)) {
        for (int it = gw; it < 96 * 8; it += NGW) {
            const int cb = it % 96, ks = it / 96, col = 64 * cb + lane;
            float acc[32];
#pragma unroll
            for (int b = 0; b < 32; ++b) acc[b] = 0.f;
            for (int k = 128 * ks; k < 128 * ks + 128; ++k) { const float w = w_ada[(size_t)k * MODW + col];
#pragma unroll
                for (int b = 0; b < 32; ++b) acc[b] += siluf_(cvec[b * DM + k]) * w; }
            const float bias = (ks == 0) ? b_ada[col] : 0.f;
#pragma unroll
            for (int b = 0; b < 32; ++b) atomicAdd(MOD + b * MODW + col, acc[b] + bias);
        }
        LAS float* scr = (LAS float*)(lds + wave * 16384);
        for (int it = gw; it < 4096 + 4 * 512; it += NGW) {
            if (it < 4096) { const int kb = it / 256, nb = it % 256, n0 = 32 * nb; p0_transpose_item(w_in, IN_W, n0 < NZ ? n0 : n0 + 8, WIN, DM, n0, kb, n0 < 1024 ? QSCALE : 1.0f, scr, lane); }
            else { const int r = it - 4096, wsel = r / 512, q = r % 512, kb = q / 32, nb = q % 32;
                const float* src = wsel == 0 ? w_br_attn : wsel == 1 ? w_br_mlstm : wsel == 2 ? w_out : peer_wq; bf16_t* dst = wsel == 0 ? WA : wsel == 1 ? WM : wsel == 2 ? WOUT : WQ;
                p0_transpose_item(src, DM, 32 * nb, dst, DM, 32 * nb, kb, 1.0f, scr, lane); }
        }
        for (int row = gw; row < 2 * NEXP; row += NGW) {
            const bool second = row >= NEXP; const int e = second ? row - NEXP : row;
            const float* s = (second ? peer_v : peer_u) + (size_t)e * DM + 16 * lane;
            f32x4 a[4]; float amax = 0.f;
#pragma unroll
            for (int j = 0; j < 4; ++j) { a[j] = *(const f32x4*)(s + 4 * j); amax = fmaxf(amax, fmaxf(fmaxf(fabsf(a[j].x), fabsf(a[j].y)), fmaxf(fabsf(a[j].z), fabsf(a[j].w)))); }
#pragma unroll
            for (int o = 1; o < 64; o <<= 1) amax = fmaxf(amax, __shfl_xor(amax, o));
            const float inv = amax > 0.f ? 127.0f / amax : 0.f; const int bias = second ? 128 : 0;
            u32x4 w;
#pragma unroll
            for (int j = 0; j < 4; ++j) { const int q0 = (int)rintf(a[j].x * inv) + bias, q1 = (int)rintf(a[j].y * inv) + bias, q2 = (int)rintf(a[j].z * inv) + bias, q3 = (int)rintf(a[j].w * inv) + bias;
                w[j] = (unsigned)(q0 & 255) | ((unsigned)(q1 & 255) << 8) | ((unsigned)(q2 & 255) << 16) | ((unsigned)(q3 & 255) << 24); }
            *(u32x4*)((second ? VT8 : UT8) + (size_t)(lane >> 3) * NEXP * 128 + (size_t)e * 128 + (lane & 7) * 16) = w;
            if (lane == 0) (second ? SVS : SUS)[e] = amax * (1.0f / 127.0f);
        }
    }
    SEAM(0);
    if (IN(1)) {
        LAS float* wif = (LAS float*)lds;
        for (int i = tid; i < 8192; i += 512) { const int k = i >> 3, j = i & 7; wif[j * 1024 + k] = w_in[(size_t)k * IN_W + NZ + j]; }
        __syncthreads();
        for (int m = gw; m < TOK; m += NGW) {
            const int b = m / SEQ;
            const f32x4* xr = (const f32x4*)(x_in + (size_t)m * DM) + lane;
            f32x4 v[4]; float s = 0.f;
#pragma unroll
            for (int j = 0; j < 4; ++j) { v[j] = xr[64 * j]; s += (v[j].x + v[j].y) + (v[j].z + v[j].w); }
            const float mean = wave_sum(s) * (1.f / DM); float s2 = 0.f;
#pragma unroll
            for (int j = 0; j < 4; ++j) { v[j] = v[j] - mean; s2 += (v[j].x * v[j].x + v[j].y * v[j].y) + (v[j].z * v[j].z + v[j].w * v[j].w); }
            const float rstd = rsqrtf(wave_sum(s2) * (1.f / DM) + LN_EPS);
            const f32x4* sh = (const f32x4*)(MOD + (size_t)b * MODW) + lane; const f32x4* sc = (const f32x4*)(MOD + (size_t)b * MODW + DM) + lane;
            unsigned long long* o8 = (unsigned long long*)(H1 + (size_t)m * DM) + lane;
            float gp[8];
#pragma unroll
            for (int g = 0; g < 8; ++g) gp[g] = 0.f;
#pragma unroll
            for (int j = 0; j < 4; ++j) { const f32x4 hh = v[j] * rstd * (sc[64 * j] + 1.0f) + sh[64 * j];
                o8[64 * j] = (unsigned long long)pk2(hh.x, hh.y) | ((unsigned long long)pk2(hh.z, hh.w) << 32);
#pragma unroll
                for (int g = 0; g < 8; ++g) { const f32x4 w = *(const LAS f32x4*)(wif + g * 1024 + 4 * (lane + 64 * j)); gp[g] += (hh.x * w.x + hh.y * w.y) + (hh.z * w.z + hh.w * w.w); } }
#pragma unroll
            for (int g = 0; g < 8; ++g) gp[g] = wave_sum(gp[g]);
            if (lane == 0) {
#pragma unroll
                for (int g = 0; g < 8; ++g) GIF[(size_t)m * 8 + g] = gp[g] + b_if[g]; }
        }
    }
    SEAM(1);
#ifndef REP2
#define REP2 1
#endif
    if (IN(2)) for (int rep2 = 0; rep2 < REP2; ++rep2) {
        pg8::Gemm g{H1, WIN, TOK, NIN, DM, DM, DM}; pg8::StaticOrder S; S.init(TOK, NIN, G, bx);
        pg8::EpiZ E{Z, GATES};
        pg8::gemm_phase<pg8::EpiZ, pg8::StaticOrder, true, true>(lds, g, S, E);
    }
    SEAM(2);
    if (IN(3)) {
        unsigned* qhead = ctl + CW_QUEUE;
        for (;;) {
            __syncthreads();
            if (tid == 0) MISC[0] = __hip_atomic_fetch_add(qhead, 1u, RLX_AGENT);
            __syncthreads();
            const int id = (int)MISC[0];
            if (id >= 128 + 2048) break;
#ifndef NO_MLS
            if (id < 128) mls::mlstm_unit(lds, Z, GIF, conv_w, conv_b, ml_norm_g, id >> 2, id & 3);
            else
#endif
#ifndef NO_ATT
            { const int idx = id - 128, qb = 7 - idx / 256, bh = idx % 256; datt::attn_unit(lds, Z, da_lambda, da_subln_g, bh >> 3, bh & 7, qb); }
#else
            {}
#endif
        }
    }
    SEAM(3);
    if (IN(4)) {
        pg8::Gemm g{Z + ZC_Q, WA, TOK, DM, DM, NZ, DM}; pg8::StaticOrder S; S.init(TOK, DM, G, bx);
        pg8::EpiGate<true> E{GATES, H1};
        pg8::gemm_phase<pg8::EpiGate<true>, pg8::StaticOrder, true, true>(lds, g, S, E);
    }
    SEAM(4);
    if (IN(5)) {
        pg8::Gemm g{Z + ZC_MV, WM, TOK, DM, DM, NZ, DM}; pg8::StaticOrder S; S.init(TOK, DM, G, bx);
        pg8::EpiGate<false> E{GATES + DM, H1};
        pg8::gemm_phase<pg8::EpiGate<false>, pg8::StaticOrder, true, true>(lds, g, S, E);
    }
    SEAM(5);
    if (IN(6)) {
        pg8::Gemm g{H1, WOUT, TOK, DM, DM, DM, DM}; pg8::StaticOrder S; S.init(TOK, DM, G, bx);
        pg8::EpiR E{x_in, MOD, R};
        pg8::gemm_phase<pg8::EpiR, pg8::StaticOrder, true, true>(lds, g, S, E);
    }
    SEAM(6);
    if (IN(7)) {
        for (int m = gw; m < TOK; m += NGW) {
            const int b = m / SEQ;
            const f32x4* rr = (const f32x4*)(R + (size_t)m * DM) + lane;
            f32x4 v[4]; float s = 0.f;
#pragma unroll
            for (int j = 0; j < 4; ++j) { v[j] = rr[64 * j]; s += (v[j].x + v[j].y) + (v[j].z + v[j].w); }
            float mean = wave_sum(s) * (1.f / DM); float s2 = 0.f;
#pragma unroll
            for (int j = 0; j < 4; ++j) { v[j] = v[j] - mean; s2 += (v[j].x * v[j].x + v[j].y * v[j].y) + (v[j].z * v[j].z + v[j].w * v[j].w); }
            float rstd = rsqrtf(wave_sum(s2) * (1.f / DM) + LN_EPS);
            f32x4* xo = (f32x4*)(X1 + (size_t)m * DM) + lane; s = 0.f;
#pragma unroll
            for (int j = 0; j < 4; ++j) { v[j] = v[j] * rstd * ((const f32x4*)ln1_g)[lane + 64 * j] + ((const f32x4*)ln1_b)[lane + 64 * j]; xo[64 * j] = v[j]; s += (v[j].x + v[j].y) + (v[j].z + v[j].w); }
            mean = wave_sum(s) * (1.f / DM); s2 = 0.f;
#pragma unroll
            for (int j = 0; j < 4; ++j) { v[j] = v[j] - mean; s2 += (v[j].x * v[j].x + v[j].y * v[j].y) + (v[j].z * v[j].z + v[j].w * v[j].w); }
            rstd = rsqrtf(wave_sum(s2) * (1.f / DM) + LN_EPS);
            const f32x4* sh = (const f32x4*)(MOD + (size_t)b * MODW + 3 * DM) + lane; const f32x4* sc = (const f32x4*)(MOD + (size_t)b * MODW + 4 * DM) + lane;
            unsigned long long* o8 = (unsigned long long*)(H2 + (size_t)m * DM) + lane;
            float amax = 0.f;
#pragma unroll
            for (int j = 0; j < 4; ++j) { const f32x4 hh = v[j] * rstd * (sc[64 * j] + 1.0f) + sh[64 * j]; o8[64 * j] = (unsigned long long)pk2(hh.x, hh.y) | ((unsigned long long)pk2(hh.z, hh.w) << 32);
                v[j] = hh; amax = fmaxf(amax, fmaxf(fmaxf(fabsf(hh.x), fabsf(hh.y)), fmaxf(fabsf(hh.z), fabsf(hh.w)))); }
#pragma unroll
            for (int o = 1; o < 64; o <<= 1) amax = fmaxf(amax, __shfl_xor(amax, o));
            const float qinv = amax > 0.f ? 127.0f / amax : 0.f;
            unsigned* q4 = (unsigned*)(H2Q + (size_t)m * DM) + lane;
#pragma unroll
            for (int j = 0; j < 4; ++j) { const int q0 = (int)rintf(v[j].x * qinv), q1 = (int)rintf(v[j].y * qinv), q2 = (int)rintf(v[j].z * qinv), q3 = (int)rintf(v[j].w * qinv);
                q4[64 * j] = (unsigned)(q0 & 255) | ((unsigned)(q1 & 255) << 8) | ((unsigned)(q2 & 255) << 16) | ((unsigned)(q3 & 255) << 24); }
            if (lane == 0) SHS[m] = amax * (1.0f / 127.0f);
        }
    }
    SEAM(7);
    if (IN(8)) {
        pg8::Gemm g{H2, WQ, TOK, DM, DM, DM, DM}; pg8::StaticOrder S; S.init(TOK, DM, G, bx);
        pg8::EpiStore E{QP};
        pg8::gemm_phase<pg8::EpiStore, pg8::StaticOrder, true, true>(lds, g, S, E);
    }
    SEAM(8);
    if (IN(9)) {
        peer::stage_keys(lds, peer_keys);
        __syncthreads();
        for (int tile = bx; tile < TOK / 32; tile += G) peer::select_tile(lds, QP, tile * 32, SELE, SELG);
    }
    SEAM(9);
    int sx = bx % 8, sr = bx / 8, sn = (G - sx + 7) / 8;
    if (IN(10) || IN(12)) {
        __syncthreads();
        if (tid == 0) { bool phys = (MK_N_LAUNCHES != N_PHASES) && lo == 0 && hi > 10; unsigned mine = 0;
            if (phys) { for (unsigned j = 0; j < 16; ++j) { const unsigned c = xb_ld(&bar.bar[XB_XCNT(j)]); if (j < 8) { if (c == 0u) phys = false; if (j == bar.x) mine = c; } else if (c != 0u) phys = false; } }
            MISC[16] = phys ? bar.x : (unsigned)sx; MISC[17] = phys ? MISC[10] : (unsigned)sr; MISC[18] = phys ? mine : (unsigned)sn; }
        __syncthreads();
        sx = (int)MISC[16]; sr = (int)MISC[17]; sn = (int)MISC[18];
    }
    if (IN(10)) {
        for (int tile = sr; tile < TOK / 32; tile += sn) { __syncthreads(); peer::u_phase_tile(lds, tile, sx, SELE, H2Q, UT8, PART); }
    }
    SEAM(10);
    if (IN(11)) { for (int m = gw; m < TOK; m += NGW) peer::red_token((size_t)m, PART, SELE, SELG, SUS, SVS, SHS, COEF, CSS); }
    SEAM(11);
    if (IN(12)) {
        for (int tile = sr; tile < TOK / 32; tile += sn) { __syncthreads(); peer::v_phase_tile(lds, tile, sx, SELE, COEF, CSS, VT8, args.out); }
    }
    SEAM(12);
    if (IN(13)) { for (int m = gw; m < TOK; m += NGW) peer::final_row((size_t)m, args.out, X1, MOD, ln2_g, ln2_b, args.out); }
#undef IN
#undef SEAM
#undef ws
#undef ctl
#undef x_in
#undef cvec
#undef w_ada
#undef b_ada
#undef w_in
#undef b_if
#undef conv_w
#undef conv_b
#undef da_lambda
#undef da_subln_g
#undef ml_norm_g
#undef w_br_attn
#undef w_br_mlstm
#undef w_out
#undef ln1_g
#undef ln1_b
#undef peer_wq
#undef peer_keys
#undef peer_u
#undef peer_v
#undef ln2_g
#undef ln2_b
#undef MOD
#undef GIF
#undef WIN
#undef WA
#undef WM
#undef WOUT
#undef WQ
#undef UT8
#undef VT8
#undef SUS
#undef SVS
#undef SHS
#undef CSS
#undef H2Q
#undef SELE
#undef SELG
#undef PART
#undef COEF
#undef H1
#undef Z
#undef R
#undef X1
#undef H2
#undef QP
#undef GATES
}

extern "C" void kernel_launch(void* const* d_in, const int* in_sizes, int n_in, void* d_out, int out_size, void* d_ws, size_t ws_size, hipStream_t stream) {
    static int grid = 0;
    if (grid == 0) {
        if (n_in != 22 || in_sizes[0] != TOK * DM || out_size != TOK * DM || ws_size < WS_END) { fprintf(stderr, "kernel_launch: unexpected shapes (n_in %d, in0 %d, out %d, ws %zu; need ws >= %zu)\n", n_in, n_in > 0 ? in_sizes[0] : -1, out_size, ws_size, (size_t)WS_END); grid = -1; return; }
        int dev = 0, cus = 0, per_cu = 0;
        if (hipGetDevice(&dev) != hipSuccess || hipDeviceGetAttribute(&cus, hipDeviceAttributeMultiprocessorCount, dev) != hipSuccess) { fprintf(stderr, "kernel_launch: device query failed\n"); grid = -1; return; }
        if (hipFuncSetAttribute((const void*)mega_fwd, hipFuncAttributeMaxDynamicSharedMemorySize, LDS_BYTES) != hipSuccess) { fprintf(stderr, "kernel_launch: hipFuncSetAttribute failed\n"); grid = -1; return; }
        if (hipOccupancyMaxActiveBlocksPerMultiprocessor(&per_cu, (const void*)mega_fwd, NWAVES * 64, LDS_BYTES) != hipSuccess || per_cu < 1) fprintf(stderr, "kernel_launch: note: occupancy query reports %d workgroups per CU\n", per_cu);
        (void)hipGetLastError();
        grid = cus;
    }
    if (grid < 0) return;
    if (hipMemsetAsync((char*)d_ws + WS_CTL, 0, CTL_ZERO_BYTES, stream) != hipSuccess) { fprintf(stderr, "kernel_launch: memset failed\n"); return; }
    Args a{};
    for (int i = 0; i < 22; ++i) a.in[i] = (const float*)d_in[i];
    a.out = (float*)d_out; a.ws = (unsigned char*)d_ws;
    for (int li = 0; li < MK_N_LAUNCHES; ++li) {
        a.ph_lo = (MK_N_LAUNCHES == N_PHASES) ? li : 0; a.ph_hi = (MK_N_LAUNCHES == N_PHASES) ? li + 1 : N_PHASES;
        hipLaunchKernelGGL(mega_fwd, dim3(grid), dim3(NWAVES * 64), LDS_BYTES, stream, a);
        const hipError_t le = hipPeekAtLastError();
        if (le != hipSuccess) { fprintf(stderr, "kernel_launch: launch %d failed: %s\n", li, hipGetErrorName(le)); break; }
    }
}
```

Before: 5.680 ms.

## Double-buffer attention K/V, prefetch mLSTM chunks, and batch row-wise phases

Attention K/V tiles now use two LDS buffers, so the next tile is stored while the current one is computed, which removes one barrier per iteration. The mLSTM unit prefetches the next chunk's conv window, gates, V and output-gate values into registers. It also computes the RMS sum-of-squares from the staged h tile instead of a separate LDS reduction. Row-wise phases (the LN/gate pass, the post-attention LN, the PEER reduction and the final LN) now process two or four tokens per wave iteration, and DRY/DUP debug macros are added. The changes cost more registers and LDS and may lower occupancy.

Measured after the change: 5.408 ms. 1.05x faster.

```diff
diff --git a/kernel.hip b/kernel.hip
--- a/kernel.hip
+++ b/kernel.hip
@@ -73,6 +73,7 @@
 }
 DI unsigned tr_base(unsigned lane, unsigned t) { const unsigned h = lane >> 5, blk = (lane >> 4) & 1, q = (lane & 15) >> 2, p = lane & 3, cl = 2 * blk + (p >> 1);
     return 256u * (8 * h + 4 * t + q) + 16u * (cl ^ (2 * h + t)) + 8u * (p & 1); }
+#define OPAQUE(x) asm volatile("" : "+v"(x))
 #define OPAQUE(x) asm volatile("" : "+v"(x))
 typedef short v4i16_t __attribute__((ext_vector_type(4)));
 DI s16x4 tr_read(const LAS unsigned char* p) { return __builtin_bit_cast(s16x4, __builtin_amdgcn_ds_read_tr16_b64_v4i16((LAS v4i16_t*)p)); }
@@ -302,11 +303,11 @@
 }
 namespace datt {
 constexpr int KROW = 144;
-constexpr int LDS_K = 0, LDS_V = 64 * KROW, LDS_ST = LDS_V + 64 * 256, STROW = 272, ST_WAVE = 32 * STROW, LDS_BYTES = LDS_ST + 8 * ST_WAVE;
+constexpr int KBUF = 64 * KROW, VBUF = 64 * 256, LDS_K = 0, LDS_V = 2 * KBUF, LDS_ST = LDS_V + 2 * VBUF, STROW = 272, ST_WAVE = 32 * STROW, LDS_BYTES = LDS_ST + 8 * ST_WAVE;
 DI unsigned vrow(unsigned key) { return (key & ~12u) | ((key & 4u) << 1) | ((key & 8u) >> 1); }
 
-DI void attn_unit(LAS unsigned char* lds, bf16_t* Z, const float* lam, const float* subln_g, int b, int h, int qb) {
-    const int tid = threadIdx.x, lane = tid & 63, r32 = lane & 31, hi = lane >> 5; const int wid = __builtin_amdgcn_readfirstlane(tid >> 6);
+template <bool DRY> DI void attn_unit(LAS unsigned char* lds, bf16_t* Z, const float* lam, const float* subln_g, int b, int h, int qb) {
+    int tid_o = threadIdx.x; OPAQUE(tid_o); const int tid = tid_o, lane = tid & 63, r32 = lane & 31, hi = lane >> 5; const int wid = __builtin_amdgcn_readfirstlane(tid >> 6);
     const size_t rowbase = (size_t)b * SEQ;
     const int q_first = qb * 256 + wid * 32, q_me = q_first + r32;
     float lam_val;
@@ -331,21 +332,28 @@
             for (int r = 0; r < 16; ++r) O[c][r] = 0.f;
         float mrun = -1e30f, lrun = 0.f;
         u32x4 pk_ = *(const u32x4*)ksrc, pv0 = *(const u32x4*)vsrc, pv1 = *(const u32x4*)(vsrc + (size_t)32 * NZ);
+        __syncthreads();
+        *(LAS u32x4*)(lds + LDS_K + k_key * KROW + k_ch * 16) = pk_;
+        *(LAS u32x4*)(lds + LDS_V + off_b(vrow(v_key0), v_ch)) = pv0;
+        *(LAS u32x4*)(lds + LDS_V + off_b(vrow(v_key0 + 32), v_ch)) = pv1;
+        { const size_t o = (size_t)64 * NZ; pk_ = *(const u32x4*)(ksrc + o); pv0 = *(const u32x4*)(vsrc + o); pv1 = *(const u32x4*)(vsrc + o + (size_t)32 * NZ); }
+        __syncthreads();
         for (int kt = 0; kt < NT; ++kt) {
-            __syncthreads();
-            *(LAS u32x4*)(lds + LDS_K + k_key * KROW + k_ch * 16) = pk_;
-            *(LAS u32x4*)(lds + LDS_V + off_b(vrow(v_key0), v_ch)) = pv0;
-            *(LAS u32x4*)(lds + LDS_V + off_b(vrow(v_key0 + 32), v_ch)) = pv1;
-            __syncthreads();
-            if (kt + 1 < NT) { const size_t o = (size_t)(kt + 1) * 64 * NZ; pk_ = *(const u32x4*)(ksrc + o); pv0 = *(const u32x4*)(vsrc + o); pv1 = *(const u32x4*)(vsrc + o + (size_t)32 * NZ); }
-            if (kt * 64 > q_first + 31) continue;
+            const int cur = kt & 1, nxt = cur ^ 1;
+            if (kt + 1 < NT) {
+                *(LAS u32x4*)(lds + LDS_K + nxt * KBUF + k_key * KROW + k_ch * 16) = pk_;
+                *(LAS u32x4*)(lds + LDS_V + nxt * VBUF + off_b(vrow(v_key0), v_ch)) = pv0;
+                *(LAS u32x4*)(lds + LDS_V + nxt * VBUF + off_b(vrow(v_key0 + 32), v_ch)) = pv1;
+                if (kt + 2 < NT) { const size_t o = (size_t)(kt + 2) * 64 * NZ; pk_ = *(const u32x4*)(ksrc + o); pv0 = *(const u32x4*)(vsrc + o); pv1 = *(const u32x4*)(vsrc + o + (size_t)32 * NZ); }
+            }
+            if (kt * 64 <= q_first + 31) {
             f32x16 p[2];
 #pragma unroll
             for (int hf = 0; hf < 2; ++hf) {
 #pragma unroll
                 for (int r = 0; r < 16; ++r) p[hf][r] = 0.f;
 #pragma unroll
-                for (int s = 0; s < 4; ++s) { const bf16x8 a = *(const LAS bf16x8*)(lds + kb + 32 * hf * KROW + s * 32); p[hf] = MFMA32(a, qf[s], p[hf]); }
+                for (int s = 0; s < 4; ++s) { const bf16x8 a = *(const LAS bf16x8*)(lds + kb + cur * KBUF + 32 * hf * KROW + s * 32); p[hf] = MFMA32(a, qf[s], p[hf]); }
             }
             if (kt * 64 + 63 > q_first) {
 #pragma unroll
@@ -376,9 +384,11 @@
             for (int c = 0; c < 4; ++c) { OPAQUE(q64); const unsigned cx = (64u * c) ^ q64;
 #pragma unroll
                 for (int ks = 0; ks < 4; ++ks) {
-                    const s16x4 lo = tr_read(lds + tb0 + cx + 4096 * ks), hi4 = tr_read(lds + tb1 + cx + 4096 * ks);
+                    const s16x4 lo = tr_read(lds + tb0 + cur * VBUF + cx + 4096 * ks), hi4 = tr_read(lds + tb1 + cur * VBUF + cx + 4096 * ks);
                     O[c] = MFMA32(cat8(lo, hi4), pf[ks], O[c]);
                 } }
+            }
+            __syncthreads();
         }
         const float ltot = lrun + __shfl_xor(lrun, 32), inv = 1.0f / ltot;
         if (m == 0) {
@@ -414,7 +424,7 @@
     bf16_t* obase = Z + (rowbase + q_first) * NZ + ZC_Q + h * 128;
 #pragma unroll
     for (int i = 0; i < 8; ++i) { const int idx = lane + 64 * i, row = idx >> 4, ch = idx & 15;
-        const u32x4 v = *(const LAS u32x4*)(stg + row * STROW + ch * 16); *(u32x4*)(obase + (size_t)row * NZ + ch * 8) = v; }
+        const u32x4 v = *(const LAS u32x4*)(stg + row * STROW + ch * 16); if (!DRY || v.x == 0x12345678u) *(u32x4*)(obase + (size_t)row * NZ + ch * 8) = v; }
 }
 }
 namespace mls {
@@ -436,8 +446,8 @@
 }
 DI float log_sigmoid(float x) { return fminf(x, 0.f) - __logf(1.0f + __expf(-fabsf(x))); }
 
-DI void mlstm_unit(LAS unsigned char* lds, bf16_t* Z, const float* GIF, const float* conv_w, const float* conv_b, const float* norm_g, int b, int hd) {
-    const int tid = threadIdx.x, lane = tid & 63; const int wid = __builtin_amdgcn_readfirstlane(tid >> 6);
+template <bool DRY> DI void mlstm_unit(LAS unsigned char* lds, bf16_t* Z, const float* GIF, const float* conv_w, const float* conv_b, const float* norm_g, int b, int hd) {
+    int tid_o = threadIdx.x; OPAQUE(tid_o); const int tid = tid_o, lane = tid & 63; const int wid = __builtin_amdgcn_readfirstlane(tid >> 6);
     LAS float* sc = (LAS float*)(lds + SC);
 #define MLS_LV unsigned L_ = lane; OPAQUE(L_); const unsigned r32 = L_ & 31, hi = L_ >> 5, rowb = 256u * r32, f16 = (((r32 & 3) << 2) | ((r32 >> 2) & 3)) << 4, q64 = ((L_ & 15) >> 2) << 6; (void)rowb; (void)f16; (void)q64; (void)hi
     f32x16 CT[4];
@@ -450,9 +460,19 @@
     const int img = wid >> 2, vc = wid & 3;
     const int st_i = wid >> 1, st_j0 = 2 * (wid & 1);
 
+    u32x4 rawn[11]; float gin = 0.f, gfn = 0.f;
+#define MLS_PREFETCH(CC) do { int tp = tid; OPAQUE(tp); const int p_mat = tp >> 8, p_ch = tp & 15, p_rg = (tp >> 4) & 15; const size_t tn = (size_t)b * SEQ + (size_t)(CC) * 128; \
+        const bf16_t* srcn = Z + (tn + p_rg * 8) * NZ + (p_mat ? ZC_MK : ZC_MQ) + hd * 128 + p_ch * 8; \
+        _Pragma("unroll") for (int j = 0; j < 11; ++j) { const int lp = (CC) * 128 + p_rg * 8 - 3 + j; rawn[j] = (u32x4){0u, 0u, 0u, 0u}; if (lp >= 0) rawn[j] = *(const u32x4*)(srcn + (ptrdiff_t)(j - 3) * NZ); } \
+        if (tp < 128) { const float* gg = GIF + (tn + tp) * 8; gin = gg[hd]; gfn = gg[4 + hd]; } } while (0)
+    MLS_PREFETCH(0);
     for (int c = 0; c < 16; ++c) {
         const size_t t0 = (size_t)b * SEQ + (size_t)c * 128;
         __syncthreads();
+        u32x4 vn[8];
+        { int tq = tid; OPAQUE(tq);
+#pragma unroll
+          for (int i = 0; i < 8; ++i) { const int idx = tq + 512 * i, row = idx >> 5, ch32 = idx & 31; vn[i] = *(const u32x4*)(Z + (t0 + row) * NZ + ZC_MV + hd * 256 + ch32 * 8); } }
         {
             int tq = tid; OPAQUE(tq);
             const int c_mat = tq >> 8, c_ch = tq & 15, c_rg = (tq >> 4) & 15;
@@ -464,24 +484,16 @@
               for (int j = 0; j < 4; ++j) { const f32x4 a = *(const f32x4*)(cwp + j * 1024), c4 = *(const f32x4*)(cwp + j * 1024 + 4);
                 cw[j][0] = a[0]; cw[j][1] = a[1]; cw[j][2] = a[2]; cw[j][3] = a[3]; cw[j][4] = c4[0]; cw[j][5] = c4[1]; cw[j][6] = c4[2]; cw[j][7] = c4[3]; }
               const f32x4 a = *(const f32x4*)cbp, c4 = *(const f32x4*)(cbp + 4); cb[0] = a[0]; cb[1] = a[1]; cb[2] = a[2]; cb[3] = a[3]; cb[4] = c4[0]; cb[5] = c4[1]; cb[6] = c4[2]; cb[7] = c4[3]; }
-            const bf16_t* src = Z + (t0 + c_rg * 8) * NZ + (c_mat ? ZC_MK : ZC_MQ) + hd * 128 + c_ch * 8;
-            float win[3][8];
-#pragma unroll
-            for (int j = 0; j < 3; ++j) {
-                const int lp = c * 128 + c_rg * 8 - 3 + j;
-                u32x4 raw = {0u, 0u, 0u, 0u};
-                if (lp >= 0) raw = *(const u32x4*)(src + (ptrdiff_t)(j - 3) * NZ);
-                win[j][0] = bf_lo(raw.x); win[j][1] = bf_hi(raw.x); win[j][2] = bf_lo(raw.y); win[j][3] = bf_hi(raw.y); win[j][4] = bf_lo(raw.z); win[j][5] = bf_hi(raw.z); win[j][6] = bf_lo(raw.w); win[j][7] = bf_hi(raw.w);
-            }
-#pragma unroll 2
+            u32x4 raw[11];
+#pragma unroll
+            for (int j = 0; j < 11; ++j) raw[j] = rawn[j];
+#pragma unroll
             for (int i = 0; i < 8; ++i) {
-                const u32x4 raw = *(const u32x4*)(src + (size_t)i * NZ);
-                float cur[8] = { bf_lo(raw.x), bf_hi(raw.x), bf_lo(raw.y), bf_hi(raw.y), bf_lo(raw.z), bf_hi(raw.z), bf_lo(raw.w), bf_hi(raw.w) };
                 float o[8];
 #pragma unroll
-                for (int e = 0; e < 8; ++e) { const float y = cb[e] + cw[0][e] * win[0][e] + cw[1][e] * win[1][e] + cw[2][e] * win[2][e] + cw[3][e] * cur[e]; o[e] = siluf_(y) * kscale; }
-#pragma unroll
-                for (int e = 0; e < 8; ++e) { win[0][e] = win[1][e]; win[1][e] = win[2][e]; win[2][e] = cur[e]; }
+                for (int e = 0; e < 8; ++e) { const int q = e >> 1; const bool hi_ = e & 1;
+                    const float x0 = hi_ ? bf_hi(raw[i][q]) : bf_lo(raw[i][q]), x1 = hi_ ? bf_hi(raw[i + 1][q]) : bf_lo(raw[i + 1][q]), x2 = hi_ ? bf_hi(raw[i + 2][q]) : bf_lo(raw[i + 2][q]), x3 = hi_ ? bf_hi(raw[i + 3][q]) : bf_lo(raw[i + 3][q]);
+                    const float y = cb[e] + cw[0][e] * x0 + cw[1][e] * x1 + cw[2][e] * x2 + cw[3][e] * x3; o[e] = siluf_(y) * kscale; }
                 u32x4 w; w.x = pk2(o[0], o[1]); w.y = pk2(o[2], o[3]); w.z = pk2(o[4], o[5]); w.w = pk2(o[6], o[7]);
                 *(LAS u32x4*)(lds + (c_mat ? KI : QI) + off_b(c_rg * 8 + i, c_ch)) = w;
             }
@@ -489,9 +501,8 @@
         { int tq = tid; OPAQUE(tq);
 #pragma unroll
         for (int i = 0; i < 8; ++i) { const int idx = tq + 512 * i, row = idx >> 5, ch32 = idx & 31;
-            const u32x4 raw = *(const u32x4*)(Z + (t0 + row) * NZ + ZC_MV + hd * 256 + ch32 * 8);
-            *(LAS u32x4*)(lds + VI + (ch32 >> 4) * 32768 + off_b(row, ch32 & 15)) = raw; } }
-        if (tid < 128) { const float* g = GIF + (t0 + tid) * 8; sc[F_IG + tid] = g[hd]; sc[F_LF + tid] = log_sigmoid(g[4 + hd]);
+            *(LAS u32x4*)(lds + VI + (ch32 >> 4) * 32768 + off_b(row, ch32 & 15)) = vn[i]; } }
+        if (tid < 128) { sc[F_IG + tid] = gin; sc[F_LF + tid] = log_sigmoid(gfn);
             if (c > 0) sc[F_N + tid] = sc[F_MISC + 1] * sc[F_N + tid] + (sc[F_NP + tid] + sc[F_NP + 128 + tid]) + (sc[F_NP + 256 + tid] + sc[F_NP + 384 + tid]); }
         __syncthreads();
         if (wid == 0) {
@@ -602,36 +613,39 @@
             const float nq2 = (sc[F_NQ2P + tid] + sc[F_NQ2P + 128 + tid]) + (sc[F_NQ2P + 256 + tid] + sc[F_NQ2P + 384 + tid]);
             sc[F_DEN + tid] = 1.0f / fmaxf(fabsf(nq1 + sc[F_INTER + tid] * nq2), sc[F_EMT + tid]); }
         __syncthreads();
-        { MLS_LV; const unsigned db = SC + 4 * F_DEN + 16 * hi, hb = VI + 2048 * hi + (32 * wid + r32) * 2, qb = SC + 4 * (F_RSQ + wid * 128) + 16 * hi;
+        u32x4 oraw[8];
+        { int tq = tid; OPAQUE(tq);
+#pragma unroll
+          for (int i = 0; i < 8; ++i) { const int idx = tq + 512 * i, row = idx >> 5, ch = idx & 31; oraw[i] = *(const u32x4*)(Z + (t0 + row) * NZ + hd * 256 + ch * 8 + ZC_MO); } }
+        { MLS_LV; const unsigned db = SC + 4 * F_DEN + 16 * hi, hb = VI + 2048 * hi + (32 * wid + r32) * 2;
 #pragma unroll
           for (int ti = 0; ti < 4; ++ti)
 #pragma unroll
             for (int r = 0; r < 16; ++r) { const int tt = 32 * ti + (r & 3) + 8 * (r >> 2); const float x = acc[ti][r] * *(const LAS float*)(lds + db + 4 * tt);
-                *(LAS bf16_t*)(lds + hb + 512 * tt) = (bf16_t)(pk2(x, 0.f) & 0xffffu);
-                float q = x * x; q += __shfl_xor(q, 1); q += __shfl_xor(q, 2); q += __shfl_xor(q, 4); q += __shfl_xor(q, 8); q += __shfl_xor(q, 16);
-                if (r32 == 0) *(LAS float*)(lds + qb + 4 * tt) = q; } }
-        __syncthreads();
+                *(LAS bf16_t*)(lds + hb + 512 * tt) = (bf16_t)(pk2(x, 0.f) & 0xffffu); } }
+        __syncthreads();
+        { const int cn = c + 1 < 16 ? c + 1 : 15; MLS_PREFETCH(cn); }
         { int tq = tid; OPAQUE(tq);
-#pragma unroll 2
-        for (int i = 0; i < 8; ++i) { const int idx = tq + 512 * i, row = idx >> 5, ch = idx & 31;
-            float ssq = 0.f;
-#pragma unroll
-            for (int w = 0; w < 8; ++w) ssq += sc[F_RSQ + w * 128 + row];
+          const f32x4 g0 = *(const f32x4*)(norm_g + hd * 256 + (tq & 31) * 8), g1 = *(const f32x4*)(norm_g + hd * 256 + (tq & 31) * 8 + 4);
+#pragma unroll
+          for (int i = 0; i < 8; ++i) { const int idx = tq + 512 * i, row = idx >> 5, ch = idx & 31;
+            const u32x4 hraw = *(const LAS u32x4*)(lds + VI + row * 512 + ch * 16);
+            const float h0 = bf_lo(hraw.x), h1 = bf_hi(hraw.x), h2 = bf_lo(hraw.y), h3 = bf_hi(hraw.y), h4 = bf_lo(hraw.z), h5 = bf_hi(hraw.z), h6 = bf_lo(hraw.w), h7 = bf_hi(hraw.w);
+            float ssq = (h0 * h0 + h1 * h1) + (h2 * h2 + h3 * h3) + (h4 * h4 + h5 * h5) + (h6 * h6 + h7 * h7);
+            ssq += __shfl_xor(ssq, 1); ssq += __shfl_xor(ssq, 2); ssq += __shfl_xor(ssq, 4); ssq += __shfl_xor(ssq, 8); ssq += __shfl_xor(ssq, 16);
             const float rstd = rsqrtf(ssq * (1.0f / 256.0f) + LN_EPS);
-            const u32x4 hraw = *(const LAS u32x4*)(lds + VI + row * 512 + ch * 16);
             bf16_t* gp = Z + (t0 + row) * NZ + hd * 256 + ch * 8;
-            const u32x4 oraw = *(const u32x4*)(gp + ZC_MO);
-            const f32x4 g0 = *(const f32x4*)(norm_g + hd * 256 + ch * 8), g1 = *(const f32x4*)(norm_g + hd * 256 + ch * 8 + 4);
             u32x4 o;
-            o.x = pk2(bf_lo(hraw.x) * rstd * g0[0] * sigmoidf_(bf_lo(oraw.x)), bf_hi(hraw.x) * rstd * g0[1] * sigmoidf_(bf_hi(oraw.x)));
-            o.y = pk2(bf_lo(hraw.y) * rstd * g0[2] * sigmoidf_(bf_lo(oraw.y)), bf_hi(hraw.y) * rstd * g0[3] * sigmoidf_(bf_hi(oraw.y)));
-            o.z = pk2(bf_lo(hraw.z) * rstd * g1[0] * sigmoidf_(bf_lo(oraw.z)), bf_hi(hraw.z) * rstd * g1[1] * sigmoidf_(bf_hi(oraw.z)));
-            o.w = pk2(bf_lo(hraw.w) * rstd * g1[2] * sigmoidf_(bf_lo(oraw.w)), bf_hi(hraw.w) * rstd * g1[3] * sigmoidf_(bf_hi(oraw.w)));
-            *(u32x4*)(gp + ZC_MV) = o; } }
+            o.x = pk2(h0 * rstd * g0[0] * sigmoidf_(bf_lo(oraw[i].x)), h1 * rstd * g0[1] * sigmoidf_(bf_hi(oraw[i].x)));
+            o.y = pk2(h2 * rstd * g0[2] * sigmoidf_(bf_lo(oraw[i].y)), h3 * rstd * g0[3] * sigmoidf_(bf_hi(oraw[i].y)));
+            o.z = pk2(h4 * rstd * g1[0] * sigmoidf_(bf_lo(oraw[i].z)), h5 * rstd * g1[1] * sigmoidf_(bf_hi(oraw[i].z)));
+            o.w = pk2(h6 * rstd * g1[2] * sigmoidf_(bf_lo(oraw[i].w)), h7 * rstd * g1[3] * sigmoidf_(bf_hi(oraw[i].w)));
+            if (!DRY || o.x == 0x12345678u) *(u32x4*)(gp + ZC_MV) = o; } }
     }
     __syncthreads();
 }
 #undef MLS_LV
+#undef MLS_PREFETCH
 }
 namespace peer {
 constexpr int KROW = 144;
@@ -652,7 +666,7 @@
 }
 
 DI void select_tile(LAS unsigned char* lds, const bf16_t* QP, int tok0, bf16_t* SELE, float* SELG) {
-    const int tid = threadIdx.x, lane = tid & 63, r32 = lane & 31, hi = lane >> 5; const int wid = __builtin_amdgcn_readfirstlane(tid >> 6);
+    int tid_o = threadIdx.x; OPAQUE(tid_o); const int tid = tid_o, lane = tid & 63, r32 = lane & 31, hi = lane >> 5; const int wid = __builtin_amdgcn_readfirstlane(tid >> 6);
     unsigned LA[16], LB[16];
 #pragma unroll
     for (int p = 0; p < 2; ++p) {
@@ -709,7 +723,7 @@
 }
 
 DI void u_phase_tile(LAS unsigned char* lds, int tile, int x, const bf16_t* SELE, const unsigned char* H2Q, const unsigned char* U8S, float* PART) {
-    const int tid = threadIdx.x, lane = tid & 63, j = lane >> 3, c = lane & 7; const int wid = __builtin_amdgcn_readfirstlane(tid >> 6);
+    int tid_o = threadIdx.x; OPAQUE(tid_o); const int tid = tid_o, lane = tid & 63, j = lane >> 3, c = lane & 7; const int wid = __builtin_amdgcn_readfirstlane(tid >> 6);
     *(LAS u32x4*)(lds + tid * 16) = *(const u32x4*)(SELE + (size_t)tile * 32 * 128 + tid * 8);
     __syncthreads();
     const unsigned char* Us = U8S + (size_t)x * NEXP * 128 + 16 * c;
@@ -733,20 +747,27 @@
         pp[0] = keep0; pp[64] = keep1;
     }
 }
-DI void red_token(size_t t, const float* PART, const bf16_t* SELE, const float* SELG, const float* SU, const float* SV, const float* SH, float* COEF, float* CS) {
-    const int lane = threadIdx.x & 63; const float sh = SH[t]; float cs = 0.f;
-#pragma unroll
-    for (int h = 0; h < 2; ++h) { const int k = lane + 64 * h; float s = 0.f;
-#pragma unroll
-        for (int xx = 0; xx < 8; ++xx) s += PART[t * 1024 + xx * 128 + k];
-        const unsigned e = SELE[t * 128 + k];
-        const float cf = SELG[t * 128 + k] * gelu_erf(s * SU[e] * sh) * SV[e];
-        COEF[t * 128 + k] = cf; cs += cf; }
-    cs = wave_sum(cs);
-    if (lane == 0) CS[t] = cs;
+DI void red_tokens4(size_t t0, const float* __restrict__ PART, const bf16_t* __restrict__ SELE, const float* __restrict__ SELG, const float* __restrict__ SU, const float* __restrict__ SV,
+                    const float* __restrict__ SH, float* __restrict__ COEF, float* __restrict__ CS) {
+    const int lane = threadIdx.x & 63;
+    float s[4][2], g[4][2], su[4][2], sv[4][2], sh[4];
+#pragma unroll
+    for (int q = 0; q < 4; ++q) { const size_t t = t0 + q; sh[q] = SH[t];
+#pragma unroll
+        for (int h = 0; h < 2; ++h) { const int k = lane + 64 * h; const unsigned e = SELE[t * 128 + k]; g[q][h] = SELG[t * 128 + k]; su[q][h] = SU[e]; sv[q][h] = SV[e];
+            float a = 0.f;
+#pragma unroll
+            for (int xx = 0; xx < 8; ++xx) a += PART[t * 1024 + xx * 128 + k];
+            s[q][h] = a; } }
+#pragma unroll
+    for (int q = 0; q < 4; ++q) { const size_t t = t0 + q; float cs = 0.f;
+#pragma unroll
+        for (int h = 0; h < 2; ++h) { const float cf = g[q][h] * gelu_erf(s[q][h] * su[q][h] * sh[q]) * sv[q][h]; COEF[t * 128 + lane + 64 * h] = cf; cs += cf; }
+        cs = wave_sum(cs);
+        if (lane == 0) CS[t] = cs; }
 }
 DI void v_phase_tile(LAS unsigned char* lds, int tile, int x, const bf16_t* SELE, const float* COEF, const float* CS, const unsigned char* V8S, float* YF) {
-    const int tid = threadIdx.x, lane = tid & 63, j = lane >> 3, c = lane & 7; const int wid = __builtin_amdgcn_readfirstlane(tid >> 6);
+    int tid_o = threadIdx.x; OPAQUE(tid_o); const int tid = tid_o, lane = tid & 63, j = lane >> 3, c = lane & 7; const int wid = __builtin_amdgcn_readfirstlane(tid >> 6);
     *(LAS u32x4*)(lds + tid * 16) = *(const u32x4*)(SELE + (size_t)tile * 32 * 128 + tid * 8);
     *(LAS u32x4*)(lds + 8192 + tid * 16) = *(const u32x4*)(COEF + (size_t)tile * 32 * 128 + tid * 4);
     *(LAS u32x4*)(lds + 16384 + tid * 16) = *(const u32x4*)(COEF + (size_t)tile * 32 * 128 + 2048 + tid * 4);
@@ -775,19 +796,25 @@
             for (int i = 0; i < 4; ++i) { f32x4 o; o[0] = acc[4 * i] - off; o[1] = acc[4 * i + 1] - off; o[2] = acc[4 * i + 2] - off; o[3] = acc[4 * i + 3] - off; *(f32x4*)(yp + 4 * i) = o; } }
     }
 }
-DI void final_row(size_t m, const float* YF, const float* X1, const float* MOD, const float* ln_g, const float* ln_b, float* OUT) {
-    const int lane = threadIdx.x & 63; const int b = (int)(m / SEQ);
-    const f32x4* yr = (const f32x4*)(YF + m * DM) + lane; const f32x4* xr = (const f32x4*)(X1 + m * DM) + lane; const f32x4* gt = (const f32x4*)(MOD + (size_t)b * MODW + 5 * DM) + lane;
-    f32x4 v[4]; float s = 0.f;
-#pragma unroll
-    for (int q = 0; q < 4; ++q) { v[q] = xr[64 * q] * ALPHA_RES + gt[64 * q] * yr[64 * q]; s += (v[q].x + v[q].y) + (v[q].z + v[q].w); }
-    const float mean = wave_sum(s) * (1.f / DM); float s2 = 0.f;
-#pragma unroll
-    for (int q = 0; q < 4; ++q) { v[q] = v[q] - mean; s2 += (v[q].x * v[q].x + v[q].y * v[q].y) + (v[q].z * v[q].z + v[q].w * v[q].w); }
-    const float rstd = rsqrtf(wave_sum(s2) * (1.f / DM) + LN_EPS);
-    f32x4* op = (f32x4*)(OUT + m * DM) + lane;
-#pragma unroll
-    for (int q = 0; q < 4; ++q) op[64 * q] = v[q] * rstd * ((const f32x4*)ln_g)[lane + 64 * q] + ((const f32x4*)ln_b)[lane + 64 * q];
+DI void final_rows2(size_t m0, size_t m1, float* YFOUT, const float* __restrict__ X1, const float* __restrict__ MOD, const float* __restrict__ ln_g, const float* __restrict__ ln_b) {
+    const int lane = threadIdx.x & 63;
+    f32x4 v[2][4];
+#pragma unroll
+    for (int r = 0; r < 2; ++r) { const size_t m = r ? m1 : m0; const int b = (int)(m / SEQ);
+        const f32x4* yr = (const f32x4*)(YFOUT + m * DM) + lane; const f32x4* xr = (const f32x4*)(X1 + m * DM) + lane; const f32x4* gt = (const f32x4*)(MOD + (size_t)b * MODW + 5 * DM) + lane;
+#pragma unroll
+        for (int q = 0; q < 4; ++q) v[r][q] = xr[64 * q] * ALPHA_RES + gt[64 * q] * yr[64 * q]; }
+#pragma unroll
+    for (int r = 0; r < 2; ++r) { const size_t m = r ? m1 : m0; float s = 0.f;
+#pragma unroll
+        for (int q = 0; q < 4; ++q) s += (v[r][q].x + v[r][q].y) + (v[r][q].z + v[r][q].w);
+        const float mean = wave_sum(s) * (1.f / DM); float s2 = 0.f;
+#pragma unroll
+        for (int q = 0; q < 4; ++q) { v[r][q] = v[r][q] - mean; s2 += (v[r][q].x * v[r][q].x + v[r][q].y * v[r][q].y) + (v[r][q].z * v[r][q].z + v[r][q].w * v[r][q].w); }
+        const float rstd = rsqrtf(wave_sum(s2) * (1.f / DM) + LN_EPS);
+        f32x4* op = (f32x4*)(YFOUT + m * DM) + lane;
+#pragma unroll
+        for (int q = 0; q < 4; ++q) op[64 * q] = v[r][q] * rstd * ((const f32x4*)ln_g)[lane + 64 * q] + ((const f32x4*)ln_b)[lane + 64 * q]; }
 }
 }
 constexpr int NWAVES = 8;
@@ -876,6 +903,76 @@
         u32x4 o; o.x = pk2(s[0 * 33], s[1 * 33]); o.y = pk2(s[2 * 33], s[3 * 33]); o.z = pk2(s[4 * 33], s[5 * 33]); o.w = pk2(s[6 * 33], s[7 * 33]);
         *(u32x4*)(WT + (size_t)(dst_row0 + n) * K + k0 + 8 * c) = o; }
     LDS_WAIT(); asm volatile("" ::: "memory");
+}
+
+
+DI void p1_rows2(int m0, int m1, int lane, const float* __restrict__ xin, const float* __restrict__ MODp, bf16_t* __restrict__ H1p, float* __restrict__ GIFp, const float* __restrict__ bif, const LAS float* wif) {
+    f32x4 v[2][4], scv[2][4], shv[2][4];
+#pragma unroll
+    for (int r = 0; r < 2; ++r) { const int m = r ? m1 : m0; const int b = m / SEQ;
+        const f32x4* xr = (const f32x4*)(xin + (size_t)m * DM) + lane; const f32x4* sh = (const f32x4*)(MODp + (size_t)b * MODW) + lane; const f32x4* sc = (const f32x4*)(MODp + (size_t)b * MODW + DM) + lane;
+#pragma unroll
+        for (int j = 0; j < 4; ++j) { v[r][j] = xr[64 * j]; scv[r][j] = sc[64 * j]; shv[r][j] = sh[64 * j]; } }
+#pragma unroll
+    for (int r = 0; r < 2; ++r) { const int m = r ? m1 : m0; float s = 0.f;
+#pragma unroll
+        for (int j = 0; j < 4; ++j) s += (v[r][j].x + v[r][j].y) + (v[r][j].z + v[r][j].w);
+        const float mean = wave_sum(s) * (1.f / DM); float s2 = 0.f;
+#pragma unroll
+        for (int j = 0; j < 4; ++j) { v[r][j] = v[r][j] - mean; s2 += (v[r][j].x * v[r][j].x + v[r][j].y * v[r][j].y) + (v[r][j].z * v[r][j].z + v[r][j].w * v[r][j].w); }
+        const float rstd = rsqrtf(wave_sum(s2) * (1.f / DM) + LN_EPS);
+        unsigned long long* o8 = (unsigned long long*)(H1p + (size_t)m * DM) + lane;
+        float gp[8];
+#pragma unroll
+        for (int g = 0; g < 8; ++g) gp[g] = 0.f;
+        const LAS float* wl = wif + 4 * lane; asm volatile("" : "+v"(wl));
+#pragma unroll
+        for (int j = 0; j < 4; ++j) { const f32x4 hh = v[r][j] * rstd * (scv[r][j] + 1.0f) + shv[r][j];
+            o8[64 * j] = (unsigned long long)pk2(hh.x, hh.y) | ((unsigned long long)pk2(hh.z, hh.w) << 32);
+#pragma unroll
+            for (int g = 0; g < 8; ++g) { const f32x4 w = *(const LAS f32x4*)(wl + g * 1024 + 256 * j); gp[g] += (hh.x * w.x + hh.y * w.y) + (hh.z * w.z + hh.w * w.w); } }
+#pragma unroll
+        for (int g = 0; g < 8; ++g) gp[g] = wave_sum(gp[g]);
+        if (lane == 0) {
+#pragma unroll
+            for (int g = 0; g < 8; ++g) GIFp[(size_t)m * 8 + g] = gp[g] + bif[g]; } }
+}
+DI void p7_rows2(int m0, int m1, int lane, const float* __restrict__ Rp, const float* __restrict__ MODp, const float* __restrict__ g1, const float* __restrict__ b1,
+                 float* __restrict__ X1p, bf16_t* __restrict__ H2p, unsigned char* __restrict__ H2Qp, float* __restrict__ SHp) {
+    f32x4 v[2][4], scv[2][4], shv[2][4];
+#pragma unroll
+    for (int r = 0; r < 2; ++r) { const int m = r ? m1 : m0; const int b = m / SEQ;
+        const f32x4* rr = (const f32x4*)(Rp + (size_t)m * DM) + lane; const f32x4* sh = (const f32x4*)(MODp + (size_t)b * MODW + 3 * DM) + lane; const f32x4* sc = (const f32x4*)(MODp + (size_t)b * MODW + 4 * DM) + lane;
+#pragma unroll
+        for (int j = 0; j < 4; ++j) { v[r][j] = rr[64 * j]; scv[r][j] = sc[64 * j]; shv[r][j] = sh[64 * j]; } }
+#pragma unroll
+    for (int r = 0; r < 2; ++r) { const int m = r ? m1 : m0; float s = 0.f;
+#pragma unroll
+        for (int j = 0; j < 4; ++j) s += (v[r][j].x + v[r][j].y) + (v[r][j].z + v[r][j].w);
+        float mean = wave_sum(s) * (1.f / DM); float s2 = 0.f;
+#pragma unroll
+        for (int j = 0; j < 4; ++j) { v[r][j] = v[r][j] - mean; s2 += (v[r][j].x * v[r][j].x + v[r][j].y * v[r][j].y) + (v[r][j].z * v[r][j].z + v[r][j].w * v[r][j].w); }
+        float rstd = rsqrtf(wave_sum(s2) * (1.f / DM) + LN_EPS);
+        f32x4* xo = (f32x4*)(X1p + (size_t)m * DM) + lane; s = 0.f;
+#pragma unroll
+        for (int j = 0; j < 4; ++j) { v[r][j] = v[r][j] * rstd * ((const f32x4*)g1)[lane + 64 * j] + ((const f32x4*)b1)[lane + 64 * j]; xo[64 * j] = v[r][j]; s += (v[r][j].x + v[r][j].y) + (v[r][j].z + v[r][j].w); }
+        mean = wave_sum(s) * (1.f / DM); s2 = 0.f;
+#pragma unroll
+        for (int j = 0; j < 4; ++j) { v[r][j] = v[r][j] - mean; s2 += (v[r][j].x * v[r][j].x + v[r][j].y * v[r][j].y) + (v[r][j].z * v[r][j].z + v[r][j].w * v[r][j].w); }
+        rstd = rsqrtf(wave_sum(s2) * (1.f / DM) + LN_EPS);
+        unsigned long long* o8 = (unsigned long long*)(H2p + (size_t)m * DM) + lane;
+        float amax = 0.f;
+#pragma unroll
+        for (int j = 0; j < 4; ++j) { const f32x4 hh = v[r][j] * rstd * (scv[r][j] + 1.0f) + shv[r][j]; o8[64 * j] = (unsigned long long)pk2(hh.x, hh.y) | ((unsigned long long)pk2(hh.z, hh.w) << 32);
+            v[r][j] = hh; amax = fmaxf(amax, fmaxf(fmaxf(fabsf(hh.x), fabsf(hh.y)), fmaxf(fabsf(hh.z), fabsf(hh.w)))); }
+#pragma unroll
+        for (int o = 1; o < 64; o <<= 1) amax = fmaxf(amax, __shfl_xor(amax, o));
+        const float qinv = amax > 0.f ? 127.0f / amax : 0.f;
+        unsigned* q4 = (unsigned*)(H2Qp + (size_t)m * DM) + lane;
+#pragma unroll
+        for (int j = 0; j < 4; ++j) { const int q0 = (int)rintf(v[r][j].x * qinv), q1 = (int)rintf(v[r][j].y * qinv), q2 = (int)rintf(v[r][j].z * qinv), q3 = (int)rintf(v[r][j].w * qinv);
+            q4[64 * j] = (unsigned)(q0 & 255) | ((unsigned)(q1 & 255) << 8) | ((unsigned)(q2 & 255) << 16) | ((unsigned)(q3 & 255) << 24); }
+        if (lane == 0) SHp[m] = amax * (1.0f / 127.0f); }
 }
 
 struct Args { const float* in[22]; float* out; unsigned char* ws; int ph_lo, ph_hi; };
@@ -990,63 +1087,58 @@
         LAS float* wif = (LAS float*)lds;
         for (int i = tid; i < 8192; i += 512) { const int k = i >> 3, j = i & 7; wif[j * 1024 + k] = w_in[(size_t)k * IN_W + NZ + j]; }
         __syncthreads();
-        for (int m = gw; m < TOK; m += NGW) {
-            const int b = m / SEQ;
-            const f32x4* xr = (const f32x4*)(x_in + (size_t)m * DM) + lane;
-            f32x4 v[4]; float s = 0.f;
-#pragma unroll
-            for (int j = 0; j < 4; ++j) { v[j] = xr[64 * j]; s += (v[j].x + v[j].y) + (v[j].z + v[j].w); }
-            const float mean = wave_sum(s) * (1.f / DM); float s2 = 0.f;
-#pragma unroll
-            for (int j = 0; j < 4; ++j) { v[j] = v[j] - mean; s2 += (v[j].x * v[j].x + v[j].y * v[j].y) + (v[j].z * v[j].z + v[j].w * v[j].w); }
-            const float rstd = rsqrtf(wave_sum(s2) * (1.f / DM) + LN_EPS);
-            const f32x4* sh = (const f32x4*)(MOD + (size_t)b * MODW) + lane; const f32x4* sc = (const f32x4*)(MOD + (size_t)b * MODW + DM) + lane;
-            unsigned long long* o8 = (unsigned long long*)(H1 + (size_t)m * DM) + lane;
-            float gp[8];
-#pragma unroll
-            for (int g = 0; g < 8; ++g) gp[g] = 0.f;
-#pragma unroll
-            for (int j = 0; j < 4; ++j) { const f32x4 hh = v[j] * rstd * (sc[64 * j] + 1.0f) + sh[64 * j];
-                o8[64 * j] = (unsigned long long)pk2(hh.x, hh.y) | ((unsigned long long)pk2(hh.z, hh.w) << 32);
-#pragma unroll
-                for (int g = 0; g < 8; ++g) { const f32x4 w = *(const LAS f32x4*)(wif + g * 1024 + 4 * (lane + 64 * j)); gp[g] += (hh.x * w.x + hh.y * w.y) + (hh.z * w.z + hh.w * w.w); } }
-#pragma unroll
-            for (int g = 0; g < 8; ++g) gp[g] = wave_sum(gp[g]);
-            if (lane == 0) {
-#pragma unroll
-                for (int g = 0; g < 8; ++g) GIF[(size_t)m * 8 + g] = gp[g] + b_if[g]; }
-        }
+        for (int m = gw; m < TOK; m += 2 * NGW) p1_rows2(m, m + NGW, lane, x_in, MOD, H1, GIF, b_if, wif);
     }
     SEAM(1);
-#ifndef REP2
-#define REP2 1
+#ifndef DUP2
+#define DUP2 0
 #endif
-    if (IN(2)) for (int rep2 = 0; rep2 < REP2; ++rep2) {
-        pg8::Gemm g{H1, WIN, TOK, NIN, DM, DM, DM}; pg8::StaticOrder S; S.init(TOK, NIN, G, bx);
-        pg8::EpiZ E{Z, GATES};
-        pg8::gemm_phase<pg8::EpiZ, pg8::StaticOrder, true, true>(lds, g, S, E);
-    }
+#ifndef DUP23
+#define DUP23 0
+#endif
+#define P2_BODY if (IN(2)) { pg8::Gemm g{H1, WIN, TOK, NIN, DM, DM, DM}; pg8::StaticOrder S; S.init(TOK, NIN, G, bx); pg8::EpiZ E{Z, GATES}; \
+        pg8::gemm_phase<pg8::EpiZ, pg8::StaticOrder, true, true>(lds, g, S, E); }
+#define P3_BODY(QOFF) if (IN(3)) { unsigned* qhead = ctl + CW_QUEUE + (QOFF); \
+        for (;;) { __syncthreads(); if (tid == 0) MISC[0] = __hip_atomic_fetch_add(qhead, 1u, RLX_AGENT); __syncthreads(); \
+            const int id = (int)MISC[0]; if (id >= 128 + 2048) break; \
+            if (id < 128) mls::mlstm_unit<false>(lds, Z, GIF, conv_w, conv_b, ml_norm_g, id >> 2, id & 3); \
+            else { const int idx = id - 128, qb = 7 - idx / 256, bh = idx % 256; datt::attn_unit<false>(lds, Z, da_lambda, da_subln_g, bh >> 3, bh & 7, qb); } } }
+#define P3A_DRY(QOFF) if (IN(3)) { unsigned* qhead = ctl + CW_QUEUE + (QOFF); \
+        for (;;) { __syncthreads(); if (tid == 0) MISC[0] = __hip_atomic_fetch_add(qhead, 1u, RLX_AGENT); __syncthreads(); \
+            const int id = (int)MISC[0]; if (id >= 2048) break; \
+            { const int idx = id, qb = 7 - idx / 256, bh = idx % 256; datt::attn_unit<true>(lds, Z, da_lambda, da_subln_g, bh >> 3, bh & 7, qb); } } }
+#define P3M_DRY(QOFF) if (IN(3)) { unsigned* qhead = ctl + CW_QUEUE + (QOFF); \
+        for (;;) { __syncthreads(); if (tid == 0) MISC[0] = __hip_atomic_fetch_add(qhead, 1u, RLX_AGENT); __syncthreads(); \
+            const int id = (int)MISC[0]; if (id >= 128) break; \
+            mls::mlstm_unit<true>(lds, Z, GIF, conv_w, conv_b, ml_norm_g, id >> 2, id & 3); } }
+#ifndef DRY3A
+#define DRY3A 0
+#endif
+#ifndef DRY3M
+#define DRY3M 0
+#endif
+    P2_BODY
+#if DUP2
     SEAM(2);
-    if (IN(3)) {
-        unsigned* qhead = ctl + CW_QUEUE;
-        for (;;) {
-            __syncthreads();
-            if (tid == 0) MISC[0] = __hip_atomic_fetch_add(qhead, 1u, RLX_AGENT);
-            __syncthreads();
-            const int id = (int)MISC[0];
-            if (id >= 128 + 2048) break;
-#ifndef NO_MLS
-            if (id < 128) mls::mlstm_unit(lds, Z, GIF, conv_w, conv_b, ml_norm_g, id >> 2, id & 3);
-            else
+    P2_BODY
 #endif
-#ifndef NO_ATT
-            { const int idx = id - 128, qb = 7 - idx / 256, bh = idx % 256; datt::attn_unit(lds, Z, da_lambda, da_subln_g, bh >> 3, bh & 7, qb); }
-#else
-            {}
+    SEAM(2);
+#if DRY3A
+    P3A_DRY(128)
+    if (IN(3)) xcd_barrier(bar);
 #endif
-        }
-    }
+#if DRY3M
+    P3M_DRY(192)
+    if (IN(3)) xcd_barrier(bar);
+#endif
+    P3_BODY(0)
     SEAM(3);
+#if DUP23
+    P2_BODY
+    SEAM(2);
+    P3_BODY(64)
+    SEAM(3);
+#endif
     if (IN(4)) {
         pg8::Gemm g{Z + ZC_Q, WA, TOK, DM, DM, NZ, DM}; pg8::StaticOrder S; S.init(TOK, DM, G, bx);
         pg8::EpiGate<true> E{GATES, H1};
@@ -1066,38 +1158,7 @@
     }
     SEAM(6);
     if (IN(7)) {
-        for (int m = gw; m < TOK; m += NGW) {
-            const int b = m / SEQ;
-            const f32x4* rr = (const f32x4*)(R + (size_t)m * DM) + lane;
-            f32x4 v[4]; float s = 0.f;
-#pragma unroll
-            for (int j = 0; j < 4; ++j) { v[j] = rr[64 * j]; s += (v[j].x + v[j].y) + (v[j].z + v[j].w); }
-            float mean = wave_sum(s) * (1.f / DM); float s2 = 0.f;
-#pragma unroll
-            for (int j = 0; j < 4; ++j) { v[j] = v[j] - mean; s2 += (v[j].x * v[j].x + v[j].y * v[j].y) + (v[j].z * v[j].z + v[j].w * v[j].w); }
-            float rstd = rsqrtf(wave_sum(s2) * (1.f / DM) + LN_EPS);
-            f32x4* xo = (f32x4*)(X1 + (size_t)m * DM) + lane; s = 0.f;
-#pragma unroll
-            for (int j = 0; j < 4; ++j) { v[j] = v[j] * rstd * ((const f32x4*)ln1_g)[lane + 64 * j] + ((const f32x4*)ln1_b)[lane + 64 * j]; xo[64 * j] = v[j]; s += (v[j].x + v[j].y) + (v[j].z + v[j].w); }
-            mean = wave_sum(s) * (1.f / DM); s2 = 0.f;
-#pragma unroll
-            for (int j = 0; j < 4; ++j) { v[j] = v[j] - mean; s2 += (v[j].x * v[j].x + v[j].y * v[j].y) + (v[j].z * v[j].z + v[j].w * v[j].w); }
-            rstd = rsqrtf(wave_sum(s2) * (1.f / DM) + LN_EPS);
-            const f32x4* sh = (const f32x4*)(MOD + (size_t)b * MODW + 3 * DM) + lane; const f32x4* sc = (const f32x4*)(MOD + (size_t)b * MODW + 4 * DM) + lane;
-            unsigned long long* o8 = (unsigned long long*)(H2 + (size_t)m * DM) + lane;
-            float amax = 0.f;
-#pragma unroll
-            for (int j = 0; j < 4; ++j) { const f32x4 hh = v[j] * rstd * (sc[64 * j] + 1.0f) + sh[64 * j]; o8[64 * j] = (unsigned long long)pk2(hh.x, hh.y) | ((unsigned long long)pk2(hh.z, hh.w) << 32);
-                v[j] = hh; amax = fmaxf(amax, fmaxf(fmaxf(fabsf(hh.x), fabsf(hh.y)), fmaxf(fabsf(hh.z), fabsf(hh.w)))); }
-#pragma unroll
-            for (int o = 1; o < 64; o <<= 1) amax = fmaxf(amax, __shfl_xor(amax, o));
-            const float qinv = amax > 0.f ? 127.0f / amax : 0.f;
-            unsigned* q4 = (unsigned*)(H2Q + (size_t)m * DM) + lane;
-#pragma unroll
-            for (int j = 0; j < 4; ++j) { const int q0 = (int)rintf(v[j].x * qinv), q1 = (int)rintf(v[j].y * qinv), q2 = (int)rintf(v[j].z * qinv), q3 = (int)rintf(v[j].w * qinv);
-                q4[64 * j] = (unsigned)(q0 & 255) | ((unsigned)(q1 & 255) << 8) | ((unsigned)(q2 & 255) << 16) | ((unsigned)(q3 & 255) << 24); }
-            if (lane == 0) SHS[m] = amax * (1.0f / 127.0f);
-        }
+        for (int m = gw; m < TOK; m += 2 * NGW) p7_rows2(m, m + NGW, lane, R, MOD, ln1_g, ln1_b, X1, H2, H2Q, SHS);
     }
     SEAM(7);
     if (IN(8)) {
@@ -1125,13 +1186,13 @@
         for (int tile = sr; tile < TOK / 32; tile += sn) { __syncthreads(); peer::u_phase_tile(lds, tile, sx, SELE, H2Q, UT8, PART); }
     }
     SEAM(10);
-    if (IN(11)) { for (int m = gw; m < TOK; m += NGW) peer::red_token((size_t)m, PART, SELE, SELG, SUS, SVS, SHS, COEF, CSS); }
+    if (IN(11)) { for (int m = 4 * gw; m < TOK; m += 4 * NGW) peer::red_tokens4((size_t)m, PART, SELE, SELG, SUS, SVS, SHS, COEF, CSS); }
     SEAM(11);
     if (IN(12)) {
         for (int tile = sr; tile < TOK / 32; tile += sn) { __syncthreads(); peer::v_phase_tile(lds, tile, sx, SELE, COEF, CSS, VT8, args.out); }
     }
     SEAM(12);
-    if (IN(13)) { for (int m = gw; m < TOK; m += NGW) peer::final_row((size_t)m, args.out, X1, MOD, ln2_g, ln2_b, args.out); }
+    if (IN(13)) { for (int m = gw; m < TOK; m += 2 * NGW) peer::final_rows2((size_t)m, (size_t)m + NGW, args.out, X1, MOD, ln2_g, ln2_b); }
 #undef IN
 #undef SEAM
 #undef ws
```
